# Kernel tuning notes

Measured on AMD Instinct MI355X. Metric: run time of the kernel, lower is better.

Reference implementation:

```python
"""One inference step of a 4-layer hybrid chunk-causal streaming encoder, for two request groups sharing weights.

Layer l (post-norm with DeepNorm residual: x <- LayerNorm(alpha * x + f(x)), alpha = (2*DEPTH)**0.25):
  even l : parallel head groups [RG-LRU (Griffin) | multi-head latent attention (DeepSeek-V3)]
           from ONE combined input projection, outputs concatenated into ONE output projection
  odd  l : multi-scale causal pooling mixer (PoolFormer style; channel groups pool over 2/4/8/16 frames)
  every l: 4-head cross-attention into 256 memory tokens, then squared-ReLU MLP (hidden 4*D_MODEL)
Token mixing is chunk-causal with CHUNK = 64 (MLA uses the block-causal chunk mask; the
convolution, the recurrence and the trailing pooling windows are strictly causal).

Inputs
  x_prompt         (BATCH, SEQ, D_MODEL)                    first frames of new streams, positions 0..SEQ-1
  x_sample         (DEC_BATCH, DEC_SEQ, D_MODEL)            next frames of running streams, positions PAST_LEN..
  mem_prompt       (BATCH, N_MEM, D_MODEL)                  memory tokens of the prompt group
  cache_mem_k/v    (DEPTH, DEC_BATCH, N_MEM, D_MODEL)       per-layer memory keys / values (4 heads packed in last dim)
  cache_mla_ckv    (N_EVEN, DEC_BATCH, PAST_LEN, KV_LORA)   RMS-normalised compressed KV latent
  cache_mla_kpe    (N_EVEN, DEC_BATCH, PAST_LEN, QK_ROPE)   decoupled rotary key (rotation applied)
  state_rglru_h    (N_EVEN, DEC_BATCH, LRU_WIDTH)           RG-LRU hidden state
  state_rglru_conv (N_EVEN, DEC_BATCH, CONV_WIDTH-1, LRU_WIDTH)  last pre-conv input rows
  state_pool       (N_ODD, DEC_BATCH, POOL_BUF, D_MODEL)    last 15 pooling-mixer input rows
  followed by the weights.

Returns (y_prompt, y_sample,
         p_conv (N_EVEN,BATCH,3,LRU_WIDTH), p_h (N_EVEN,BATCH,LRU_WIDTH),
         p_ckv (N_EVEN,BATCH,SEQ,KV_LORA), p_kpe (N_EVEN,BATCH,SEQ,QK_ROPE),
         p_pool (N_ODD,BATCH,POOL_BUF,D_MODEL),
         p_mem_k (DEPTH,BATCH,N_MEM,D_MODEL), p_mem_v (DEPTH,BATCH,N_MEM,D_MODEL),
         s_conv (N_EVEN,DEC_BATCH,3,LRU_WIDTH), s_h (N_EVEN,DEC_BATCH,LRU_WIDTH),
         s_ckv (N_EVEN,DEC_BATCH,DEC_SEQ,KV_LORA), s_kpe (N_EVEN,DEC_BATCH,DEC_SEQ,QK_ROPE),
         s_pool (N_ODD,DEC_BATCH,POOL_BUF,D_MODEL))
"""
import jax, jax.numpy as jnp
from jax import lax

D_MODEL = 2048
BATCH = 4
SEQ = 2048
DEPTH = 4
DEC_BATCH = 8
DEC_SEQ = 32
PAST_LEN = 1024

CHUNK = 64
N_EVEN = (DEPTH + 1) // 2
N_ODD = DEPTH // 2
LRU_WIDTH = D_MODEL // 2
LRU_HEADS = 8
LRU_BLOCK = LRU_WIDTH // LRU_HEADS
CONV_WIDTH = 4
LRU_C = 8.0
MLA_HEADS = 8
QK_NOPE = 128
QK_ROPE = 64
V_DIM = 128
Q_LORA = 512
KV_LORA = 256
ROPE_THETA = 10000.0
Q_BLOCK = 128
IN_COLS = 2 * LRU_WIDTH + Q_LORA + KV_LORA + QK_ROPE
MIX_OUT = LRU_WIDTH + MLA_HEADS * V_DIM
POOL_WINDOWS = (2, 4, 8, 16)
POOL_GROUPS = 4
POOL_GW = D_MODEL // POOL_GROUPS
POOL_BUF = 15
N_MEM = 256
MEM_HEADS = 4
MEM_HEAD_DIM = D_MODEL // MEM_HEADS
D_FF = 4 * D_MODEL
DN_ALPHA = (2.0 * DEPTH) ** 0.25
DN_BETA = (8.0 * DEPTH) ** -0.25
LN_EPS = 1e-5
RMS_EPS = 1e-6


F32 = jnp.float32


def layer_norm(x, g, b):
    xf = x.astype(F32)
    mu = jnp.mean(xf, -1, keepdims=True)
    var = jnp.mean(jnp.square(xf - mu), -1, keepdims=True)
    return ((xf - mu) * lax.rsqrt(var + LN_EPS) * g.astype(F32) + b.astype(F32)).astype(x.dtype)


def rms_norm(x, g):
    xf = x.astype(F32)
    return (xf * lax.rsqrt(jnp.mean(jnp.square(xf), -1, keepdims=True) + RMS_EPS) * g.astype(F32)).astype(x.dtype)


def rope(x, pos):
    half = QK_ROPE // 2
    inv = ROPE_THETA ** (-jnp.arange(half, dtype=F32) / half)
    ang = pos.astype(F32)[:, None] * inv[None, :]
    shape = (pos.shape[0],) + (1,) * (x.ndim - 3) + (half,)
    cos, sin = jnp.cos(ang).reshape(shape), jnp.sin(ang).reshape(shape)
    xf = x.astype(F32)
    x1, x2 = xf[..., :half], xf[..., half:]
    return jnp.concatenate([x1 * cos - x2 * sin, x1 * sin + x2 * cos], -1).astype(x.dtype)


def causal_conv(u, buf, w, b):
    full = jnp.concatenate([buf, u], axis=1)
    T = u.shape[1]
    y = b
    for k in range(CONV_WIDTH):
        y = y + w[k] * full[:, k:k + T]
    return y, full[:, full.shape[1] - (CONV_WIDTH - 1):]


def rg_lru(u, h0, ga_w, ga_b, gx_w, gx_b, lam):
    B, T, _ = u.shape
    ub = u.reshape(B, T, LRU_HEADS, LRU_BLOCK)
    r = jax.nn.sigmoid(jnp.einsum('bthi,hij->bthj', ub, ga_w) + ga_b).reshape(B, T, LRU_WIDTH)
    ig = jax.nn.sigmoid(jnp.einsum('bthi,hij->bthj', ub, gx_w) + gx_b).reshape(B, T, LRU_WIDTH)
    log_a = -LRU_C * r.astype(F32) * jax.nn.softplus(-lam.astype(F32))
    a = jnp.exp(log_a)
    bterm = jnp.sqrt(-jnp.expm1(2.0 * log_a)) * (ig * u).astype(F32)
    bterm = bterm.at[:, 0].add(a[:, 0] * h0.astype(F32))

    def combine(left, right):
        a1, b1 = left
        a2, b2 = right
        return a1 * a2, a2 * b1 + b2

    _, h = lax.associative_scan(combine, (a, bterm), axis=1)
    return h.astype(u.dtype), h[:, -1].astype(u.dtype)


def mla_attention(q_nope, q_pe, ckv, kpe, q_pos, w_uk, w_uv):
    B, Tq = q_nope.shape[:2]
    q_lat = jnp.einsum('bqhn,chn->bqhc', q_nope, w_uk)
    scale = (QK_NOPE + QK_ROPE) ** -0.5
    k_chunk = jnp.arange(ckv.shape[1]) // CHUNK

    def block(args):
        ql, qp, qpos = args
        s = jnp.einsum('bqhc,bkc->bhqk', ql, ckv) + jnp.einsum('bqhr,bkr->bhqk', qp, kpe)
        s = s.astype(F32) * scale
        mask = k_chunk[None, :] <= (qpos // CHUNK)[:, None]
        s = jnp.where(mask[None, None], s, -jnp.inf)
        p = jax.nn.softmax(s, axis=-1).astype(ckv.dtype)
        return jnp.einsum('bhqk,bkc->bqhc', p, ckv)

    if Tq > Q_BLOCK and Tq % Q_BLOCK == 0:
        nb = Tq // Q_BLOCK
        split = lambda t: jnp.moveaxis(t.reshape((B, nb, Q_BLOCK) + t.shape[2:]), 1, 0)
        o = lax.map(block, (split(q_lat), split(q_pe), q_pos.reshape(nb, Q_BLOCK)))
        o_lat = jnp.moveaxis(o, 0, 1).reshape(B, Tq, MLA_HEADS, KV_LORA)
    else:
        o_lat = block((q_lat, q_pe, q_pos))
    return jnp.einsum('bqhc,chv->bqhv', o_lat, w_uv).reshape(B, Tq, MLA_HEADS * V_DIM)


def rec_attn_mixer(x, pos, conv_buf, h0, ckv_past, kpe_past,
                   w_in, q_norm_g, w_uq, kv_norm_g, w_uk, w_uv,
                   conv_w, conv_b, ga_w, ga_b, gx_w, gx_b, lam, w_out):
    B, T, _ = x.shape
    z = x @ w_in
    o1 = LRU_WIDTH
    o2 = o1 + LRU_WIDTH
    o3 = o2 + Q_LORA
    o4 = o3 + KV_LORA
    u, gate, c_q, c_kv, k_pe = z[..., :o1], z[..., o1:o2], z[..., o2:o3], z[..., o3:o4], z[..., o4:]
    u_c, new_conv = causal_conv(u, conv_buf, conv_w, conv_b)
    h, h_last = rg_lru(u_c, h0, ga_w, ga_b, gx_w, gx_b, lam)
    rec_out = h * jax.nn.gelu(gate)
    q = (rms_norm(c_q, q_norm_g) @ w_uq).reshape(B, T, MLA_HEADS, QK_NOPE + QK_ROPE)
    q_nope, q_pe = q[..., :QK_NOPE], rope(q[..., QK_NOPE:], pos)
    ckv_new = rms_norm(c_kv, kv_norm_g)
    kpe_new = rope(k_pe, pos)
    ckv_all = jnp.concatenate([ckv_past, ckv_new], axis=1)
    kpe_all = jnp.concatenate([kpe_past, kpe_new], axis=1)
    attn_out = mla_attention(q_nope, q_pe, ckv_all, kpe_all, pos, w_uk, w_uv)
    out = jnp.concatenate([rec_out, attn_out], axis=-1) @ w_out
    return out, new_conv, h_last, ckv_new, kpe_new


def pool_mixer(x, pos, pool_buf, pool_w, pool_scale):
    B, T, D = x.shape
    full_x = jnp.concatenate([pool_buf, x], axis=1)
    full = full_x.astype(F32)
    cs = jnp.concatenate([jnp.zeros((B, 1, D), F32), jnp.cumsum(full, axis=1)], axis=1)
    end = cs[:, POOL_BUF + 1:]
    outs = []
    for g, w in enumerate(POOL_WINDOWS):
        sl = slice(g * POOL_GW, (g + 1) * POOL_GW)
        start = cs[:, POOL_BUF + 1 - w:POOL_BUF + 1 - w + T, sl]
        cnt = jnp.minimum(pos + 1, w).astype(F32)[None, :, None]
        outs.append((end[..., sl] - start) / cnt - full[:, POOL_BUF:, sl])
    d = jnp.stack(outs, axis=2).astype(x.dtype)
    y = jnp.einsum('btgi,gij->btgj', d, pool_w).reshape(B, T, D) * pool_scale
    return y, full_x[:, full_x.shape[1] - POOL_BUF:]


def cross_attention(x, mem_k, mem_v, wq, wo):
    B, T, _ = x.shape
    q = (x @ wq).reshape(B, T, MEM_HEADS, MEM_HEAD_DIM)
    k = mem_k.reshape(B, -1, MEM_HEADS, MEM_HEAD_DIM)
    v = mem_v.reshape(B, -1, MEM_HEADS, MEM_HEAD_DIM)
    s = jnp.einsum('bqhd,bkhd->bhqk', q, k).astype(F32) * (MEM_HEAD_DIM ** -0.5)
    p = jax.nn.softmax(s, axis=-1).astype(x.dtype)
    o = jnp.einsum('bhqk,bkhd->bqhd', p, v).reshape(B, T, D_MODEL)
    return o @ wo


def sq_relu_mlp(x, w_up, w_down):
    return jnp.square(jax.nn.relu(x @ w_up)) @ w_down


def trunk(x, t_past, mem_k, mem_v, conv_buf, h0, ckv_past, kpe_past, pool_buf, W):
    T = x.shape[1]
    pos = t_past + jnp.arange(T)
    convs, hs, ckvs, kpes, pools = [], [], [], [], []
    for l in range(DEPTH):
        j = l // 2
        if l % 2 == 0:
            mix, c, hh, ck, kp = rec_attn_mixer(
                x, pos, conv_buf[j], h0[j], ckv_past[j], kpe_past[j],
                W['w_in'][j], W['q_norm_g'][j], W['w_uq'][j], W['kv_norm_g'][j], W['w_uk'][j], W['w_uv'][j],
                W['conv_w'][j], W['conv_b'][j], W['gate_a_w'][j], W['gate_a_b'][j],
                W['gate_x_w'][j], W['gate_x_b'][j], W['lru_lambda'][j], W['w_out'][j])
            convs.append(c); hs.append(hh); ckvs.append(ck); kpes.append(kp)
        else:
            mix, pb = pool_mixer(x, pos, pool_buf[j], W['pool_w'][j], W['pool_scale'][j])
            pools.append(pb)
        x = layer_norm(DN_ALPHA * x + mix, W['ln_g'][l, 0], W['ln_b'][l, 0])
        x = layer_norm(DN_ALPHA * x + cross_attention(x, mem_k[l], mem_v[l], W['xa_wq'][l], W['xa_wo'][l]),
                       W['ln_g'][l, 1], W['ln_b'][l, 1])
        x = layer_norm(DN_ALPHA * x + sq_relu_mlp(x, W['mlp_up'][l], W['mlp_down'][l]),
                       W['ln_g'][l, 2], W['ln_b'][l, 2])
    return x, jnp.stack(convs), jnp.stack(hs), jnp.stack(ckvs), jnp.stack(kpes), jnp.stack(pools)


def setup_inputs(seed: int = 0) -> dict:
    key = jax.random.key(seed)
    ks = iter(jax.random.split(key, 40))
    nrm = lambda shape, scale: scale * jax.random.normal(next(ks), shape, F32)
    u = jax.random.uniform(next(ks), (N_EVEN, LRU_WIDTH), F32, 0.9, 0.999)
    s = u ** (1.0 / LRU_C)
    lru_lambda = jnp.log(s) - jnp.log1p(-s)
    return {
        'x_prompt': nrm((BATCH, SEQ, D_MODEL), 1.0),
        'x_sample': nrm((DEC_BATCH, DEC_SEQ, D_MODEL), 1.0),
        'mem_prompt': nrm((BATCH, N_MEM, D_MODEL), 1.0),
        'cache_mem_k': nrm((DEPTH, DEC_BATCH, N_MEM, D_MODEL), 1.0),
        'cache_mem_v': nrm((DEPTH, DEC_BATCH, N_MEM, D_MODEL), 1.0),
        'cache_mla_ckv': nrm((N_EVEN, DEC_BATCH, PAST_LEN, KV_LORA), 1.0),
        'cache_mla_kpe': nrm((N_EVEN, DEC_BATCH, PAST_LEN, QK_ROPE), 1.0),
        'state_rglru_h': nrm((N_EVEN, DEC_BATCH, LRU_WIDTH), 1.0),
        'state_rglru_conv': nrm((N_EVEN, DEC_BATCH, CONV_WIDTH - 1, LRU_WIDTH), 1.0),
        'state_pool': nrm((N_ODD, DEC_BATCH, POOL_BUF, D_MODEL), 1.0),
        'w_in': nrm((N_EVEN, D_MODEL, IN_COLS), D_MODEL ** -0.5),
        'q_norm_g': 1.0 + nrm((N_EVEN, Q_LORA), 0.02),
        'w_uq': nrm((N_EVEN, Q_LORA, MLA_HEADS * (QK_NOPE + QK_ROPE)), Q_LORA ** -0.5),
        'kv_norm_g': 1.0 + nrm((N_EVEN, KV_LORA), 0.02),
        'w_uk': nrm((N_EVEN, KV_LORA, MLA_HEADS, QK_NOPE), KV_LORA ** -0.5),
        'w_uv': nrm((N_EVEN, KV_LORA, MLA_HEADS, V_DIM), KV_LORA ** -0.5),
        'conv_w': nrm((N_EVEN, CONV_WIDTH, LRU_WIDTH), CONV_WIDTH ** -0.5),
        'conv_b': nrm((N_EVEN, LRU_WIDTH), 0.01),
        'gate_a_w': nrm((N_EVEN, LRU_HEADS, LRU_BLOCK, LRU_BLOCK), LRU_BLOCK ** -0.5),
        'gate_a_b': nrm((N_EVEN, LRU_HEADS, LRU_BLOCK), 0.01),
        'gate_x_w': nrm((N_EVEN, LRU_HEADS, LRU_BLOCK, LRU_BLOCK), LRU_BLOCK ** -0.5),
        'gate_x_b': nrm((N_EVEN, LRU_HEADS, LRU_BLOCK), 0.01),
        'lru_lambda': lru_lambda,
        'w_out': nrm((N_EVEN, MIX_OUT, D_MODEL), DN_BETA * MIX_OUT ** -0.5),
        'pool_w': nrm((N_ODD, POOL_GROUPS, POOL_GW, POOL_GW), DN_BETA * POOL_GW ** -0.5),
        'pool_scale': 1.0 + nrm((N_ODD, D_MODEL), 0.1),
        'xa_wq': nrm((DEPTH, D_MODEL, D_MODEL), D_MODEL ** -0.5),
        'xa_wk': nrm((DEPTH, D_MODEL, D_MODEL), D_MODEL ** -0.5),
        'xa_wv': nrm((DEPTH, D_MODEL, D_MODEL), D_MODEL ** -0.5),
        'xa_wo': nrm((DEPTH, D_MODEL, D_MODEL), DN_BETA * D_MODEL ** -0.5),
        'mlp_up': nrm((DEPTH, D_MODEL, D_FF), D_MODEL ** -0.5),
        'mlp_down': nrm((DEPTH, D_FF, D_MODEL), DN_BETA * D_FF ** -0.5),
        'ln_g': 1.0 + nrm((DEPTH, 3, D_MODEL), 0.02),
        'ln_b': nrm((DEPTH, 3, D_MODEL), 0.02),
    }


def reference(x_prompt, x_sample, mem_prompt, cache_mem_k, cache_mem_v, cache_mla_ckv, cache_mla_kpe,
              state_rglru_h, state_rglru_conv, state_pool,
              w_in, q_norm_g, w_uq, kv_norm_g, w_uk, w_uv, conv_w, conv_b,
              gate_a_w, gate_a_b, gate_x_w, gate_x_b, lru_lambda, w_out,
              pool_w, pool_scale, xa_wq, xa_wk, xa_wv, xa_wo, mlp_up, mlp_down, ln_g, ln_b):
    W = dict(w_in=w_in, q_norm_g=q_norm_g, w_uq=w_uq, kv_norm_g=kv_norm_g, w_uk=w_uk, w_uv=w_uv,
             conv_w=conv_w, conv_b=conv_b, gate_a_w=gate_a_w, gate_a_b=gate_a_b,
             gate_x_w=gate_x_w, gate_x_b=gate_x_b, lru_lambda=lru_lambda, w_out=w_out,
             pool_w=pool_w, pool_scale=pool_scale, xa_wq=xa_wq, xa_wo=xa_wo,
             mlp_up=mlp_up, mlp_down=mlp_down, ln_g=ln_g, ln_b=ln_b)
    bp = x_prompt.shape[0]
    dt = x_prompt.dtype
    p_mem_k = jnp.einsum('bmd,lde->lbme', mem_prompt, xa_wk)
    p_mem_v = jnp.einsum('bmd,lde->lbme', mem_prompt, xa_wv)
    y_prompt, p_conv, p_h, p_ckv, p_kpe, p_pool = trunk(
        x_prompt, 0, p_mem_k, p_mem_v,
        jnp.zeros((N_EVEN, bp, CONV_WIDTH - 1, LRU_WIDTH), dt),
        jnp.zeros((N_EVEN, bp, LRU_WIDTH), dt),
        jnp.zeros((N_EVEN, bp, 0, KV_LORA), dt),
        jnp.zeros((N_EVEN, bp, 0, QK_ROPE), dt),
        jnp.zeros((N_ODD, bp, POOL_BUF, D_MODEL), dt), W)
    y_sample, s_conv, s_h, s_ckv, s_kpe, s_pool = trunk(
        x_sample, cache_mla_ckv.shape[2], cache_mem_k, cache_mem_v,
        state_rglru_conv, state_rglru_h, cache_mla_ckv, cache_mla_kpe, state_pool, W)
    return (y_prompt, y_sample, p_conv, p_h, p_ckv, p_kpe, p_pool, p_mem_k, p_mem_v,
            s_conv, s_h, s_ckv, s_kpe, s_pool)
```

## Files before the change

### kernel.hip

```cpp
#include <hip/hip_runtime.h>
#include <cstdio>
#include <cstdint>

#ifndef MK_LAUNCHES
#define MK_LAUNCHES 1
#endif

#define LAS __attribute__((address_space(3)))
#define DI __device__ __forceinline__
typedef unsigned short bf16_t;
typedef short bf16x8 __attribute__((ext_vector_type(8)));
typedef short s16x4 __attribute__((ext_vector_type(4)));
typedef float f32x4 __attribute__((ext_vector_type(4)));
typedef float f32x16 __attribute__((ext_vector_type(16)));
typedef unsigned u32x4 __attribute__((ext_vector_type(4)));
typedef unsigned u32x2 __attribute__((ext_vector_type(2)));
typedef __bf16 bf2_t __attribute__((ext_vector_type(2)));
typedef float f2_t __attribute__((ext_vector_type(2)));

DI int lane_id_asm() { int l; asm volatile("v_mbcnt_lo_u32_b32 %0, -1, 0\n\tv_mbcnt_hi_u32_b32 %0, -1, %0" : "=v"(l)); return l; }
DI unsigned pk2(float lo, float hi) { f2_t v = {lo, hi}; return __builtin_bit_cast(unsigned, __builtin_convertvector(v, bf2_t)); }
DI float bflo(unsigned w) { return __uint_as_float(w << 16); }
DI float bfhi(unsigned w) { return __uint_as_float(w & 0xffff0000u); }
DI float bf2f(bf16_t b) { return __uint_as_float(((unsigned)b) << 16); }

#define XB_TMO      128
#define XB_XCNT(j)  (256  + 64 * (j))
#define XB_XSUB(j)  (1280 + 64 * (j))
#define XB_XGEN(j)  (2304 + 64 * (j))
#define XB_TOP      3328
#define XB_TOPGEN   3392
#define XCD_BAR_WORDS 3456
#define XB_SPIN_CAP (1u << 18)

__device__ __forceinline__ unsigned xb_ld(unsigned* p)              { return __hip_atomic_load(p, __ATOMIC_RELAXED, __HIP_MEMORY_SCOPE_AGENT); }
__device__ __forceinline__ unsigned xb_add(unsigned* p, unsigned v) { return __hip_atomic_fetch_add(p, v, __ATOMIC_RELAXED, __HIP_MEMORY_SCOPE_AGENT); }
__device__ __forceinline__ unsigned xb_xcc_id() { return (unsigned)__builtin_amdgcn_s_getreg((3 << 11) | 20) & 0xFu; }
#define XB_SPIN(cond, bar) do { unsigned _sp = 0; while (cond) { __builtin_amdgcn_s_sleep(1); \
    if ((++_sp & 255u) == 0u) { if (xb_ld(&(bar)[XB_TMO])) break; if (_sp > XB_SPIN_CAP) { atomicAdd(&(bar)[XB_TMO], 1u); break; } } } } while (0)

struct XcdBarrier {
    unsigned* bar; unsigned x;
    volatile LAS unsigned* st;
};
__device__ __forceinline__ XcdBarrier xcd_barrier_post(unsigned* bar, volatile LAS unsigned* st) {
    XcdBarrier b; b.bar = bar; b.x = xb_xcc_id(); b.st = st;
    if (threadIdx.x == 0) (void)xb_add(&bar[XB_XCNT(b.x)], 1u);
    return b;
}
__device__ __forceinline__ void xcd_barrier_complete(unsigned* bar, unsigned x, unsigned& nloc, unsigned& nx) {
    const unsigned G = gridDim.x * gridDim.y * gridDim.z;
    unsigned sum, cnt, mine, sp = 0u;
    for (;;) {
        sum = 0u; cnt = 0u; mine = 0u;
#pragma unroll
        for (unsigned j = 0; j < 16; ++j) { const unsigned c = xb_ld(&bar[XB_XCNT(j)]); sum += c; cnt += (c > 0u) ? 1u : 0u; mine = (j == x) ? c : mine; }
        if (sum == G) break;
        __builtin_amdgcn_s_sleep(1);
        if ((++sp & 255u) == 0u) { if (xb_ld(&bar[XB_TMO])) break; if (sp > XB_SPIN_CAP) { atomicAdd(&bar[XB_TMO], 1u); break; } }
    }
    nloc = mine > 0u ? mine : 1u; nx = cnt > 0u ? cnt : 1u;
}
__device__ __forceinline__ void xcd_barrier(const XcdBarrier& b) {
    asm volatile("s_waitcnt vmcnt(0)" ::: "memory");
    __syncthreads();
    if (threadIdx.x == 0) {
        unsigned* bar = b.bar;
        __builtin_amdgcn_s_waitcnt(0);
        unsigned nloc = b.st[0], nx = b.st[1];
        if (nloc == 0u) { xcd_barrier_complete(bar, b.x, nloc, nx); b.st[0] = nloc; b.st[1] = nx; }
        const unsigned old = xb_add(&bar[XB_XSUB(b.x)], 1u);
        const unsigned gen = old / nloc;
        if (old + 1u == (gen + 1u) * nloc) {
            __builtin_amdgcn_fence(__ATOMIC_RELEASE, "agent");
            asm volatile("s_waitcnt vmcnt(0)" ::: "memory");
            const unsigned og = xb_add(&bar[XB_TOP], 1u);
            const unsigned tg = og / nx;
            if (og + 1u == (tg + 1u) * nx) xb_add(&bar[XB_TOPGEN], 1u);
            else XB_SPIN(xb_ld(&bar[XB_TOPGEN]) == tg, bar);
            __builtin_amdgcn_fence(__ATOMIC_ACQUIRE, "agent");
            xb_add(&bar[XB_XGEN(b.x)], 1u);
            asm volatile("s_waitcnt vmcnt(0)" ::: "memory");
        } else {
            XB_SPIN(xb_ld(&bar[XB_XGEN(b.x)]) == gen, bar);
            __builtin_amdgcn_fence(__ATOMIC_ACQUIRE, "agent");
            asm volatile("s_waitcnt vmcnt(0)" ::: "memory");
        }
    }
    __syncthreads();
}

constexpr int D = 2048, RP = 8192, RS = 256, R = RP + RS, RPAD = R + 256;
constexpr int INC = 2880, INP = 3072;
constexpr int KEYS = 16640, KEYSPAD = KEYS + 64;
constexpr int DFF = 8192;
constexpr float DN_ALPHA = 1.681792830507429f;
constexpr float LN_EPS = 1e-5f, RMS_EPS = 1e-6f;
constexpr int NPH = 2 + 14 * 4;
constexpr int LDS_BYTES = 147456;
constexpr int STAGE_OFF = 0, MISC_OFF = 131072;

constexpr size_t O_Y = 0;
constexpr size_t O_PCONV = 17301504, O_PH = 17326080, O_PCKV = 17334272, O_PKPE = 21528576, O_PPOOL = 22577152;
constexpr size_t O_PMEMK = 22822912, O_PMEMV = 31211520, O_SCONV = 39600128, O_SH = 39649280, O_SCKV = 39665664, O_SKPE = 39796736, O_SPOOL = 39829504;
constexpr size_t O_END = 40321024;

constexpr size_t al(size_t x) { return (x + 255) & ~(size_t)255; }
constexpr size_t WS_CTL = 0;
constexpr size_t CTL_BYTES = 65536;
constexpr size_t WS_ROPE = WS_CTL + CTL_BYTES;
constexpr size_t WS_WIN = WS_ROPE + 2 * 2048 * 32 * 4;
constexpr size_t WS_WUQ = WS_WIN + (size_t)2 * INP * 2048 * 2;
constexpr size_t WS_WUK = WS_WUQ + (size_t)2 * 1536 * 512 * 2;
constexpr size_t WS_WUV = WS_WUK + (size_t)2 * 1024 * 256 * 2;
constexpr size_t WS_WGT = WS_WUV + (size_t)2 * 1024 * 256 * 2;
constexpr size_t WS_WOUT = WS_WGT + (size_t)2 * 2048 * 256 * 2;
constexpr size_t WS_WPOOL = WS_WOUT + (size_t)2 * 2048 * 2048 * 2;
constexpr size_t WS_WQ = WS_WPOOL + (size_t)2 * 2048 * 512 * 2;
constexpr size_t WS_WK = WS_WQ + (size_t)4 * 2048 * 2048 * 2;
constexpr size_t WS_WV = WS_WK + (size_t)4 * 2048 * 2048 * 2;
constexpr size_t WS_WO = WS_WV + (size_t)4 * 2048 * 2048 * 2;
constexpr size_t WS_WUP = WS_WO + (size_t)4 * 2048 * 2048 * 2;
constexpr size_t WS_WDN = WS_WUP + (size_t)4 * 8192 * 2048 * 2;
constexpr size_t WS_XF = WS_WDN + (size_t)4 * 8192 * 2048 * 2;
constexpr size_t WS_XB = WS_XF + (size_t)R * D * 4;
constexpr size_t WS_TB = WS_XB + (size_t)RPAD * D * 2;
constexpr size_t WS_MEMK = WS_TB + (size_t)R * D * 4;
constexpr size_t WS_MEMVT = WS_MEMK + (size_t)4 * 12 * 256 * 2048 * 2;
constexpr size_t WS_CKV = WS_MEMVT + (size_t)4 * 12 * 256 * 2048 * 2;
constexpr size_t WS_KPE = WS_CKV + (size_t)2 * KEYSPAD * 256 * 2;
constexpr size_t WS_MEMBF = WS_KPE + (size_t)2 * KEYSPAD * 64 * 2;
constexpr size_t WS_SCR = al(WS_MEMBF + (size_t)1024 * 2048 * 2);
constexpr size_t WS_ZB = WS_SCR;
constexpr size_t WS_UCB = WS_ZB + (size_t)R * INP * 2;
constexpr size_t WS_CQN = WS_UCB + (size_t)RPAD * 1024 * 2;
constexpr size_t WS_GAT = WS_CQN + (size_t)RPAD * 512 * 2;
constexpr size_t WS_Q = WS_GAT + (size_t)R * 2048 * 2;
constexpr size_t WS_KN = WS_Q + (size_t)RPAD * 1536 * 2;
constexpr size_t WS_VT = WS_KN + (size_t)KEYSPAD * 1024 * 2;
constexpr size_t WS_MIX = al(WS_VT + (size_t)1024 * KEYS * 2 + 4096);
constexpr size_t WS_SCR_END1 = WS_MIX + (size_t)RPAD * 2048 * 2;
constexpr size_t WS_QX = WS_SCR;
constexpr size_t WS_E = WS_QX + (size_t)RPAD * 2048 * 2;
constexpr size_t WS_RS4 = WS_E + (size_t)RPAD * 1024 * 2;
constexpr size_t WS_OX = WS_RS4 + (size_t)R * 16 * 4;
constexpr size_t WS_SCR_END2 = WS_OX + (size_t)RPAD * 2048 * 2;
static_assert(WS_SCR_END2 <= WS_Q, "cross scratch must stay inside the dead mixer buffers");
constexpr size_t WS_HB = WS_SCR;
constexpr size_t WS_SCR_END3 = WS_HB + (size_t)RPAD * DFF * 2;
constexpr size_t WS_END = (WS_SCR_END1 > WS_SCR_END3 ? WS_SCR_END1 : WS_SCR_END3) + 4096;
static_assert(WS_END < (1ull << 32), "GEMM operand offsets are 32-bit");

struct Params {
    const float* in[34];
    float* out;
    unsigned char* ws;
    int ph_lo, ph_hi;
};

constexpr int HTB = 128 * 64 * 2;
DI int lds_byte(int r, int c) { const int st = (r >> 4) * 2 + (c >> 5), rr = r & 15, cc = c & 31, ob = rr * 64 + cc * 2; return st * 1024 + (ob ^ (((ob >> 9) & 1) << 5)); }
DI void stage_rc(int b, int& Rr, int& C) { const int st = b / 1024, sb = b % 1024, swz = sb ^ (((sb >> 9) & 1) << 5); Rr = (st >> 1) * 16 + swz / 64; C = (st & 1) * 32 + (swz % 64) / 2; }
DI int perm32(int rho) { const int n = rho >> 4, i = rho & 15; return 8 * (i >> 2) + 4 * n + (i & 3); }

struct GUnit { unsigned A, B; long ooff; long ooff2; int r0, c0, nvalid, aux; };

template <class Epi, class Dec>
DI void gemm_phase(const int wave_id, const char* wsb, LAS unsigned char* lds, const int K, const int lda, const int ldb, const int first, const int stride, const int count, const Dec& Dc, const Epi& E) {
    const int lane = lane_id_asm(), wid = wave_id, tid = wid * 64 + lane,
               wr = wid >> 2, wc = wid & 3, fr = lane & 15, fq = lane >> 4;
    const int nt = K / 64;
    __builtin_amdgcn_s_waitcnt(0);
    if (first >= count) return;
    unsigned voffA[2], voffB[2];
#pragma unroll
    for (int i = 0; i < 2; ++i) { int Rr, C; stage_rc(tid * 16 + i * 8192, Rr, C); const int Rb = Epi::PERM ? ((Rr & ~31) + perm32(Rr & 31)) : Rr;
        voffA[i] = (unsigned)(Rr * lda + C) * 2u; voffB[i] = (unsigned)(Rb * ldb + C) * 2u; }
    const unsigned kstep = 128u;
    const unsigned hstepA = 128u * (unsigned)lda * 2u, hstepB = 128u * (unsigned)ldb * 2u;
    const unsigned ldsw = (unsigned)wid * 1024u;
    const int aoff = lds_byte(wr * 64 + fr, fq * 8), boff = lds_byte(wc * 32 + fr, fq * 8);
#define PG8_SA(b, h) (((b) * 2 + (h)) * HTB)
#define PG8_SB(b, h) ((4 + (b) * 2 + (h)) * HTB)
#define PG8_STAGE(bufoff, gbase, voff) do { _Pragma("unroll") for (int _i = 0; _i < 2; ++_i) \
        __builtin_amdgcn_global_load_lds((const unsigned*)(wsb + (size_t)(unsigned)((gbase) + (voff)[_i])), (LAS unsigned*)(lds + (bufoff) + ldsw + _i * 8192), 16, 0, 0); } while (0)
#define PG8_LDA(dst, b, h) do { _Pragma("unroll") for (int m = 0; m < 4; ++m) _Pragma("unroll") for (int k = 0; k < 2; ++k) dst[m][k] = *(const LAS bf16x8*)(lds + PG8_SA(b, h) + aoff + m * 2048 + k * 1024); } while (0)
#define PG8_LDB(dst, b, h) do { _Pragma("unroll") for (int n = 0; n < 2; ++n) _Pragma("unroll") for (int k = 0; k < 2; ++k) dst[n][k] = *(const LAS bf16x8*)(lds + PG8_SB(b, h) + boff + n * 2048 + k * 1024); } while (0)
#define PG8_MMA(ai, bj, At, Bt) do { __builtin_amdgcn_s_setprio(1); _Pragma("unroll") for (int m = 0; m < 4; ++m) _Pragma("unroll") for (int n = 0; n < 2; ++n) _Pragma("unroll") for (int k = 0; k < 2; ++k) \
        acc[ai][bj][m][n] = __builtin_amdgcn_mfma_f32_16x16x32_bf16(Bt[n][k], At[m][k], acc[ai][bj][m][n], 0, 0, 0); __builtin_amdgcn_s_setprio(0); } while (0)
#define PG8_WAIT_V(n) asm volatile("s_waitcnt vmcnt(" #n ")" ::: "memory")
#define PG8_WAIT_L(n) asm volatile("s_waitcnt lgkmcnt(" #n ")" ::: "memory")
#define PG8_BAR __builtin_amdgcn_s_barrier()
#define PG8_SCHED __builtin_amdgcn_sched_barrier(0)
    int L = first;
    unsigned cA, cB;
    { GUnit u0; Dc(L, u0); cA = u0.A; cB = u0.B; }
    f32x4 acc[2][2][4][2];
#pragma unroll
    for (int a = 0; a < 2; ++a)
#pragma unroll
        for (int b = 0; b < 2; ++b)
#pragma unroll
            for (int m = 0; m < 4; ++m)
#pragma unroll
                for (int n = 0; n < 2; ++n) acc[a][b][m][n] = (f32x4){0.f, 0.f, 0.f, 0.f};
    bf16x8 At[4][2], B0[2][2], B1[2][2];
    PG8_STAGE(PG8_SB(0, 0), cB, voffB); PG8_STAGE(PG8_SB(0, 1), cB + hstepB, voffB); PG8_STAGE(PG8_SA(0, 0), cA, voffA); PG8_STAGE(PG8_SA(0, 1), cA + hstepA, voffA);
    if (wr == 1) PG8_BAR;
    PG8_WAIT_V(2); PG8_BAR;
    PG8_STAGE(PG8_SB(1, 0), cB + kstep, voffB); PG8_STAGE(PG8_SA(1, 0), cA + kstep, voffA); PG8_STAGE(PG8_SB(1, 1), cB + hstepB + kstep, voffB);
    PG8_WAIT_V(6); PG8_BAR;
    for (;;) {
        const bool has_next = (L + stride) < count;
        unsigned nA = cA, nB = cB;
        if (has_next) { GUnit un; Dc(L + stride, un); nA = un.A; nB = un.B; }
        for (int t = 0; t < nt; t += 2) {
            const bool last = (t == nt - 2);
            const unsigned a1 = cA + (unsigned)(t + 1) * kstep;
            const unsigned a2 = last ? nA : cA + (unsigned)(t + 2) * kstep; const unsigned b2 = last ? nB : cB + (unsigned)(t + 2) * kstep;
            const unsigned a3 = a2 + kstep, b3 = b2 + kstep;
            PG8_LDB(B0, 0, 0); PG8_LDB(B1, 0, 1); PG8_SCHED; PG8_LDA(At, 0, 0); PG8_STAGE(PG8_SA(1, 1), a1 + hstepA, voffA);
            PG8_WAIT_V(8); PG8_WAIT_L(0); PG8_BAR; PG8_MMA(0, 0, At, B0); PG8_MMA(0, 1, At, B1); PG8_BAR; PG8_SCHED;
            PG8_LDA(At, 0, 1); PG8_STAGE(PG8_SB(0, 0), b2, voffB); PG8_STAGE(PG8_SB(0, 1), b2 + hstepB, voffB); PG8_STAGE(PG8_SA(0, 0), a2, voffA);
            PG8_WAIT_V(8); PG8_WAIT_L(0); PG8_BAR; PG8_MMA(1, 0, At, B0); PG8_MMA(1, 1, At, B1); PG8_BAR; PG8_SCHED;
            PG8_LDB(B0, 1, 0); PG8_LDB(B1, 1, 1); PG8_SCHED; PG8_LDA(At, 1, 0); PG8_STAGE(PG8_SA(0, 1), a2 + hstepA, voffA);
            PG8_WAIT_V(8); PG8_WAIT_L(0); PG8_BAR; PG8_MMA(0, 0, At, B0); PG8_MMA(0, 1, At, B1); PG8_BAR; PG8_SCHED;
            PG8_LDA(At, 1, 1); PG8_STAGE(PG8_SB(1, 0), b3, voffB); PG8_STAGE(PG8_SB(1, 1), b3 + hstepB, voffB); PG8_STAGE(PG8_SA(1, 0), a3, voffA);
            PG8_WAIT_V(8); PG8_WAIT_L(0); PG8_BAR; PG8_MMA(1, 0, At, B0); PG8_MMA(1, 1, At, B1); PG8_BAR; PG8_SCHED;
        }
        if (wr == 0) PG8_BAR;
        { GUnit uc; Dc(L, uc); int fr2 = fr, fq2 = fq; asm volatile("" : "+v"(fr2), "+v"(fq2)); E(acc, uc, wr, wc, fr2, fq2); }
        if (!has_next) break;
#pragma unroll
        for (int a = 0; a < 2; ++a)
#pragma unroll
            for (int b = 0; b < 2; ++b)
#pragma unroll
                for (int m = 0; m < 4; ++m)
#pragma unroll
                    for (int n = 0; n < 2; ++n) acc[a][b][m][n] = (f32x4){0.f, 0.f, 0.f, 0.f};
        cA = nA; cB = nB; L += stride;
        if (wr == 1) PG8_BAR;
    }
    PG8_WAIT_V(0);
    PG8_BAR;
#undef PG8_SA
#undef PG8_SB
#undef PG8_STAGE
#undef PG8_LDA
#undef PG8_LDB
#undef PG8_MMA
#undef PG8_WAIT_V
#undef PG8_WAIT_L
#undef PG8_BAR
#undef PG8_SCHED
}

enum { BF_PLAIN = 0, BF_SIGMOID = 1, BF_ROPE = 2, BF_EXP = 3, BF_DIV = 4, BF_RELU2 = 5 };
template <int MODE> struct EpiBF {
    static constexpr bool PERM = true;
    bf16_t* O; int ldc;
    const float* bias;
    const float* rcos; const float* rsin;
    float* rs4;
    float scale;
    DI void operator()(const f32x4 (&acc)[2][2][4][2], const GUnit& u, int wr, int wc, int fr, int fq) const {
#pragma unroll
        for (int ai = 0; ai < 2; ++ai)
#pragma unroll
            for (int m = 0; m < 4; ++m) {
                const int r = ai * 128 + wr * 64 + m * 16 + fr;
                const bool ok = r < u.nvalid;
                float rsum = 0.f, inv = 1.f; int pos = 0;
                if (MODE == BF_DIV) { const f32x4 p = *(const f32x4*)(rs4 + ((size_t)(u.r0 + r) * 4 + u.aux) * 4); inv = 1.0f / ((p[0] + p[1]) + (p[2] + p[3])); }
                if (MODE == BF_ROPE) { const int gr = u.r0 + r; pos = gr < RP ? (gr & 2047) : 1024 + ((gr - RP) & 31); }
#pragma unroll
                for (int bj = 0; bj < 2; ++bj) {
                    const int c = bj * 128 + wc * 32 + fq * 8;
                    f32x4 v0 = acc[ai][bj][m][0], v1 = acc[ai][bj][m][1];
                    if (MODE == BF_SIGMOID) {
                        const f32x4 b0 = *(const f32x4*)(bias + u.c0 + c), b1 = *(const f32x4*)(bias + u.c0 + c + 4);
#pragma unroll
                        for (int j = 0; j < 4; ++j) { v0[j] = 1.0f / (1.0f + __expf(-(v0[j] + b0[j]))); v1[j] = 1.0f / (1.0f + __expf(-(v1[j] + b1[j]))); }
                    }
                    if (MODE == BF_ROPE) {
                        const int dd = (u.c0 + c) % 192;
                        if (dd >= 128) {
                            const int i0 = (dd - 128) >> 1;
                            const f32x4 cs = *(const f32x4*)(rcos + pos * 32 + i0), sn = *(const f32x4*)(rsin + pos * 32 + i0);
                            const float a0 = v0[0] * cs[0] - v0[1] * sn[0], a1 = v0[0] * sn[0] + v0[1] * cs[0];
                            const float a2 = v0[2] * cs[1] - v0[3] * sn[1], a3 = v0[2] * sn[1] + v0[3] * cs[1];
                            const float b0 = v1[0] * cs[2] - v1[1] * sn[2], b1 = v1[0] * sn[2] + v1[1] * cs[2];
                            const float b2 = v1[2] * cs[3] - v1[3] * sn[3], b3 = v1[2] * sn[3] + v1[3] * cs[3];
                            v0 = (f32x4){a0, a1, a2, a3}; v1 = (f32x4){b0, b1, b2, b3};
                        }
                    }
                    if (MODE == BF_EXP) {
#pragma unroll
                        for (int j = 0; j < 4; ++j) { v0[j] = __expf(v0[j] * scale); v1[j] = __expf(v1[j] * scale); }
                        rsum += ((v0[0] + v0[1]) + (v0[2] + v0[3])) + ((v1[0] + v1[1]) + (v1[2] + v1[3]));
                    }
                    if (MODE == BF_DIV) { v0 *= inv; v1 *= inv; }
                    if (MODE == BF_RELU2) {
#pragma unroll
                        for (int j = 0; j < 4; ++j) { const float a = fmaxf(v0[j], 0.f), b = fmaxf(v1[j], 0.f); v0[j] = a * a; v1[j] = b * b; }
                    }
                    u32x4 w; w.x = pk2(v0[0], v0[1]); w.y = pk2(v0[2], v0[3]); w.z = pk2(v1[0], v1[1]); w.w = pk2(v1[2], v1[3]);
                    if (ok) *(u32x4*)(O + u.ooff + (size_t)r * ldc + c) = w;
                }
                if (MODE == BF_EXP) {
                    rsum += __shfl_xor(rsum, 16); rsum += __shfl_xor(rsum, 32);
                    if (fq == 0 && ok) rs4[((size_t)(u.r0 + r) * 4 + u.aux) * 4 + wc] = rsum;
                }
                asm volatile("" ::: "memory");
            }
    }
};
enum { F_RESID = 0, F_MEMKV = 1 };
template <int MODE> struct EpiF32 {
    static constexpr bool PERM = false;
    float* O; int ldc;
    const float* X;
    const float* scale;
    bf16_t* O2; int ldc2;
    DI void operator()(const f32x4 (&acc)[2][2][4][2], const GUnit& u, int wr, int wc, int fr, int fq) const {
#pragma unroll
        for (int ai = 0; ai < 2; ++ai)
#pragma unroll
            for (int m = 0; m < 4; ++m) {
                const int r = ai * 128 + wr * 64 + m * 16 + fr;
#pragma unroll
                for (int bj = 0; bj < 2; ++bj)
#pragma unroll
                    for (int n = 0; n < 2; ++n) {
                        const int c = bj * 128 + wc * 32 + n * 16 + fq * 4;
                        const size_t off = (size_t)u.ooff + (size_t)r * ldc + c;
                        f32x4 v = acc[ai][bj][m][n];
                        if (MODE == F_RESID) {
                            const f32x4 x = *(const f32x4*)(X + off);
                            if (scale) v *= *(const f32x4*)(scale + u.c0 + c);
                            v = x * DN_ALPHA + v;
                            *(f32x4*)(O + off) = v;
                        } else {
                            *(f32x4*)(O + off) = v;
                            if (u.ooff2 >= 0) { u32x2 w; w.x = pk2(v[0], v[1]); w.y = pk2(v[2], v[3]); *(u32x2*)(O2 + (size_t)u.ooff2 + (size_t)r * ldc2 + c) = w; }
                        }
                    }
                asm volatile("" ::: "memory");
            }
    }
};

DI void tile_of(int u, int nM, int nN, int& pm, int& pn) {
    const int nig = 8 * nN; const int gid = u / nig; const int fm = gid * 8; const int gsz = (nM - fm) < 8 ? (nM - fm) : 8; const int w = u - gid * nig; pm = fm + w % gsz; pn = w / gsz; }
struct DecDense {
    unsigned A, B; int lda, ldb, ldc, nM, nN, grp, acw;
    DI void operator()(int L, GUnit& u) const { int pm, pn; tile_of(L, nM, nN, pm, pn);
        u.A = A + (unsigned)(pm * 256 * lda + (pn / grp) * acw) * 2u; u.B = B + (unsigned)(pn * 256 * ldb) * 2u;
        u.ooff = (long)pm * 256 * ldc + (long)pn * 256; u.ooff2 = -1; u.r0 = pm * 256; u.c0 = pn * 256; u.nvalid = 256; u.aux = 0; }
};
struct DecMemKV {
    unsigned mem, wk, wv;
    DI void operator()(int L, GUnit& u) const { const int which = L >> 5, t = L & 31, l = which >> 1, kv = which & 1, pm = t & 3, pn = t >> 2;
        u.A = mem + (unsigned)(pm * 256 * 2048) * 2u; u.B = (kv ? wv : wk) + (unsigned)(l * 2048 * 2048 + pn * 256 * 2048) * 2u;
        u.ooff = (long)(kv ? O_PMEMV : O_PMEMK) + (long)l * 2097152 + (long)pm * 256 * 2048 + pn * 256;
        u.ooff2 = kv ? -1 : ((long)(l * 12 + pm) * 256 * 2048 + pn * 256);
        u.r0 = pm * 256; u.c0 = pn * 256; u.nvalid = 256; u.aux = 0; }
};
struct DecMemVT {
    unsigned wv, mem;
    DI void operator()(int L, GUnit& u) const { const int l = L >> 5, t = L & 31, pm = t & 7, pn = t >> 3;
        u.A = wv + (unsigned)(l * 2048 * 2048 + pm * 256 * 2048) * 2u; u.B = mem + (unsigned)(pn * 256 * 2048) * 2u;
        u.ooff = ((long)(l * 12 + pn) * 2048 + pm * 256) * 256; u.ooff2 = -1; u.r0 = pm * 256; u.c0 = 0; u.nvalid = 256; u.aux = 0; }
};
struct DecXS {
    unsigned qx, memk;
    DI void operator()(int L, GUnit& u) const {
        int sg, h, r0, nv;
        if (L < 128) { const int panel = L & 7, bh = L >> 3; h = bh & 3; sg = bh >> 2; r0 = sg * 2048 + panel * 256; nv = 256; }
        else { const int s = L - 128; h = s & 3; const int b = s >> 2; sg = 4 + b; r0 = RP + b * 32; nv = 32; }
        u.A = qx + (unsigned)(r0 * 2048 + h * 512) * 2u; u.B = memk + (unsigned)(sg * 256 * 2048 + h * 512) * 2u;
        u.ooff = (long)r0 * 1024 + h * 256; u.ooff2 = -1; u.r0 = r0; u.c0 = 0; u.nvalid = nv; u.aux = h; }
};
struct DecXPV {
    unsigned e, memvt;
    DI void operator()(int L, GUnit& u) const {
        int sg, h, half, r0, nv;
        if (L < 256) { const int panel = L & 7, x = L >> 3; half = x & 1; h = (x >> 1) & 3; sg = x >> 3; r0 = sg * 2048 + panel * 256; nv = 256; }
        else { const int s = L - 256; half = s & 1; h = (s >> 1) & 3; const int b = s >> 3; sg = 4 + b; r0 = RP + b * 32; nv = 32; }
        u.A = e + (unsigned)(r0 * 1024 + h * 256) * 2u; u.B = memvt + (unsigned)((sg * 2048 + h * 512 + half * 256) * 256) * 2u;
        u.ooff = (long)r0 * 2048 + h * 512 + half * 256; u.ooff2 = -1; u.r0 = r0; u.c0 = h * 512 + half * 256; u.nvalid = nv; u.aux = h; }
};

DI int first_of(int vcu, int G, int off) { int f = vcu - (off % G); return f < 0 ? f + G : f; }

struct Frame {
    LAS unsigned char* lds;
    int tid, lane, wave, G, vcu;
};
DI Frame refresh(const Frame& F0) { Frame F = F0; F.lane = lane_id_asm(); F.tid = F.wave * 64 + F.lane; return F; }

DI int uq_rowmap(int n) { const int h = n / 192, d = n - h * 192; if (d < 128) return n; const int e = d - 128; return h * 192 + 128 + 2 * (e & 31) + (e >> 5); }
DI void tr_job(const Frame& F, int& off, const float* src, int lds_, int K, int N, bf16_t* dst, int ldd, int dcol0, int rowmap) {
    LAS float* tile = (LAS float*)(F.lds + STAGE_OFF);
    const int tK = K / 128, tN = N / 128, nt = tK * tN;
    for (int t = first_of(F.vcu, F.G, off); t < nt; t += F.G) {
        const int tk = t / tN, tn = t - tk * tN;
        const float* s = src + (size_t)(tk * 128) * lds_ + tn * 128;
#pragma unroll
        for (int i = 0; i < 8; ++i) { const int idx = F.tid + i * 512; const int rr = idx >> 5, c4 = (idx & 31) * 4;
            const f32x4 v = *(const f32x4*)(s + (size_t)rr * lds_ + c4);
            tile[rr * 129 + c4 + 0] = v[0]; tile[rr * 129 + c4 + 1] = v[1]; tile[rr * 129 + c4 + 2] = v[2]; tile[rr * 129 + c4 + 3] = v[3]; }
        __syncthreads();
#pragma unroll
        for (int i = 0; i < 4; ++i) { const int idx = F.tid + i * 512; const int n = idx >> 4, k8 = (idx & 15) * 8;
            u32x4 w;
            w.x = pk2(tile[(k8 + 0) * 129 + n], tile[(k8 + 1) * 129 + n]); w.y = pk2(tile[(k8 + 2) * 129 + n], tile[(k8 + 3) * 129 + n]);
            w.z = pk2(tile[(k8 + 4) * 129 + n], tile[(k8 + 5) * 129 + n]); w.w = pk2(tile[(k8 + 6) * 129 + n], tile[(k8 + 7) * 129 + n]);
            const int ng = tn * 128 + n; const int nr = rowmap ? uq_rowmap(ng) : ng;
            *(u32x4*)(dst + (size_t)nr * ldd + dcol0 + tk * 128 + k8) = w; }
        __syncthreads();
    }
    off += nt;
}
DI void cvt_job(const Frame& F, const float* src, bf16_t* dst, float* dstf, size_t n) {
    const size_t n4 = n >> 2;
    for (size_t i = (size_t)F.vcu * 512 + F.tid; i < n4; i += (size_t)F.G * 512) {
        const f32x4 v = *(const f32x4*)(src + i * 4);
        u32x2 w; w.x = pk2(v[0], v[1]); w.y = pk2(v[2], v[3]);
        *(u32x2*)(dst + i * 4) = w;
        if (dstf) *(f32x4*)(dstf + i * 4) = v;
    }
}
DI void zero_job(const Frame& F, void* dst, size_t bytes) {
    const size_t n = bytes >> 4;
    for (size_t i = (size_t)F.vcu * 512 + F.tid; i < n; i += (size_t)F.G * 512) ((u32x4*)dst)[i] = (u32x4){0u, 0u, 0u, 0u};
}

DI void p0_prologue(const Frame& F0, const Params& p) {
    const Frame F = refresh(F0);
    unsigned char* ws = p.ws;
    int off = 0;
    for (int j = 0; j < 2; ++j) {
        tr_job(F, off, p.in[10] + (size_t)j * 2048 * INC, INC, 2048, 2816, (bf16_t*)(ws + WS_WIN) + (size_t)j * INP * 2048, 2048, 0, 0);
        tr_job(F, off, p.in[12] + (size_t)j * 512 * 1536, 1536, 512, 1536, (bf16_t*)(ws + WS_WUQ) + (size_t)j * 1536 * 512, 512, 0, 1);
        tr_job(F, off, p.in[14] + (size_t)j * 256 * 1024, 1024, 256, 1024, (bf16_t*)(ws + WS_WUK) + (size_t)j * 1024 * 256, 256, 0, 0);
        tr_job(F, off, p.in[15] + (size_t)j * 256 * 1024, 1024, 256, 1024, (bf16_t*)(ws + WS_WUV) + (size_t)j * 1024 * 256, 256, 0, 0);
        for (int h = 0; h < 8; ++h) {
            bf16_t* g = (bf16_t*)(ws + WS_WGT) + (size_t)j * 2048 * 256 + (size_t)h * 256 * 256;
            tr_job(F, off, p.in[18] + ((size_t)j * 8 + h) * 128 * 128, 128, 128, 128, g, 256, (h & 1) * 128, 0);
            tr_job(F, off, p.in[20] + ((size_t)j * 8 + h) * 128 * 128, 128, 128, 128, g + 128 * 256, 256, (h & 1) * 128, 0);
        }
        tr_job(F, off, p.in[23] + (size_t)j * 2048 * 2048, 2048, 2048, 2048, (bf16_t*)(ws + WS_WOUT) + (size_t)j * 2048 * 2048, 2048, 0, 0);
        for (int g = 0; g < 4; ++g)
            tr_job(F, off, p.in[24] + ((size_t)j * 4 + g) * 512 * 512, 512, 512, 512, (bf16_t*)(ws + WS_WPOOL) + (size_t)j * 2048 * 512 + (size_t)g * 512 * 512, 512, 0, 0);
    }
    for (int l = 0; l < 4; ++l) {
        tr_job(F, off, p.in[26] + (size_t)l * 2048 * 2048, 2048, 2048, 2048, (bf16_t*)(ws + WS_WQ) + (size_t)l * 2048 * 2048, 2048, 0, 0);
        tr_job(F, off, p.in[27] + (size_t)l * 2048 * 2048, 2048, 2048, 2048, (bf16_t*)(ws + WS_WK) + (size_t)l * 2048 * 2048, 2048, 0, 0);
        tr_job(F, off, p.in[28] + (size_t)l * 2048 * 2048, 2048, 2048, 2048, (bf16_t*)(ws + WS_WV) + (size_t)l * 2048 * 2048, 2048, 0, 0);
        tr_job(F, off, p.in[29] + (size_t)l * 2048 * 2048, 2048, 2048, 2048, (bf16_t*)(ws + WS_WO) + (size_t)l * 2048 * 2048, 2048, 0, 0);
        tr_job(F, off, p.in[30] + (size_t)l * 2048 * 8192, 8192, 2048, 8192, (bf16_t*)(ws + WS_WUP) + (size_t)l * 8192 * 2048, 2048, 0, 0);
        tr_job(F, off, p.in[31] + (size_t)l * 8192 * 2048, 2048, 8192, 2048, (bf16_t*)(ws + WS_WDN) + (size_t)l * 2048 * 8192, 8192, 0, 0);
        for (int b = 0; b < 8; ++b)
            tr_job(F, off, p.in[4] + ((size_t)l * 8 + b) * 256 * 2048, 2048, 256, 2048, (bf16_t*)(ws + WS_MEMVT) + ((size_t)l * 12 + 4 + b) * 2048 * 256, 256, 0, 0);
        cvt_job(F, p.in[3] + (size_t)l * 8 * 256 * 2048, (bf16_t*)(ws + WS_MEMK) + ((size_t)l * 12 + 4) * 256 * 2048, nullptr, (size_t)8 * 256 * 2048);
    }
    for (int j = 0; j < 2; ++j) {
        const float* src = p.in[10] + (size_t)j * 2048 * INC; bf16_t* dst = (bf16_t*)(ws + WS_WIN) + (size_t)j * INP * 2048;
        for (int i = F.vcu * 512 + F.tid; i < 64 * 2048; i += F.G * 512) { const int k = i >> 6, n = 2816 + (i & 63); dst[(size_t)n * 2048 + k] = (bf16_t)(pk2(src[(size_t)k * INC + n], 0.f) & 0xffffu); }
        zero_job(F, dst + (size_t)INC * 2048, (size_t)(INP - INC) * 2048 * 2);
        bf16_t* g = (bf16_t*)(ws + WS_WGT) + (size_t)j * 2048 * 256;
        for (int i = F.vcu * 512 + F.tid; i < 2048 * 16; i += F.G * 512) { const int row = i >> 4, c8 = (i & 15) * 8; const int h = row >> 8; *(u32x4*)(g + (size_t)row * 256 + (1 - (h & 1)) * 128 + c8) = (u32x4){0u, 0u, 0u, 0u}; }
    }
    cvt_job(F, p.in[0], (bf16_t*)(ws + WS_XB), (float*)(ws + WS_XF), (size_t)RP * D);
    cvt_job(F, p.in[1], (bf16_t*)(ws + WS_XB) + (size_t)RP * D, (float*)(ws + WS_XF) + (size_t)RP * D, (size_t)RS * D);
    cvt_job(F, p.in[2], (bf16_t*)(ws + WS_MEMBF), nullptr, (size_t)1024 * 2048);
    for (int j = 0; j < 2; ++j) {
        bf16_t* ck = (bf16_t*)(ws + WS_CKV) + (size_t)j * KEYSPAD * 256; bf16_t* kp = (bf16_t*)(ws + WS_KPE) + (size_t)j * KEYSPAD * 64;
        const float* sck = p.in[5] + (size_t)j * 8 * 1024 * 256; const float* skp = p.in[6] + (size_t)j * 8 * 1024 * 64;
        for (int i = F.vcu * 512 + F.tid; i < 8 * 1024 * 64; i += F.G * 512) {
            const int row = i >> 6, c4 = (i & 63) * 4, b = row >> 10, t = row & 1023;
            const f32x4 v = *(const f32x4*)(sck + (size_t)row * 256 + c4); u32x2 w; w.x = pk2(v[0], v[1]); w.y = pk2(v[2], v[3]);
            *(u32x2*)(ck + (size_t)(RP + b * 1056 + t) * 256 + c4) = w; }
        for (int i = F.vcu * 512 + F.tid; i < 8 * 1024 * 32; i += F.G * 512) {
            const int row = i >> 5, ii = i & 31, b = row >> 10, t = row & 1023;
            const float x1 = skp[(size_t)row * 64 + ii], x2 = skp[(size_t)row * 64 + 32 + ii];
            *(unsigned*)(kp + (size_t)(RP + b * 1056 + t) * 64 + 2 * ii) = pk2(x1, x2); }
    }
    { float* gb = (float*)(ws + WS_CTL + 32768);
      for (int i = F.vcu * 512 + F.tid; i < 2 * 2048; i += F.G * 512) { const int jj = i >> 11, h = (i >> 8) & 7, e = i & 255;
          gb[i] = e < 128 ? p.in[19][((size_t)jj * 8 + h) * 128 + e] : p.in[21][((size_t)jj * 8 + h) * 128 + (e - 128)]; } }
    { float* rc = (float*)(ws + WS_ROPE); float* rsn = rc + 2048 * 32;
      for (int i = F.vcu * 512 + F.tid; i < 2048 * 32; i += F.G * 512) { const int pos = i >> 5, ii = i & 31;
          const float inv = powf(10000.0f, -(float)ii / 32.0f); const float ang = (float)pos * inv; rc[i] = (float)cos((double)ang); rsn[i] = (float)sin((double)ang); } }
}

DI void ln_phase(const Frame& F0, const float* tb, const float* g, const float* b, float* xf, bf16_t* xb) {
    const Frame F = refresh(F0);
    for (int r = F.vcu * 8 + F.wave; r < R; r += F.G * 8) {
        const float* src = tb + (size_t)r * D;
        f32x4 v[8]; float s = 0.f;
#pragma unroll
        for (int i = 0; i < 8; ++i) { v[i] = *(const f32x4*)(src + (i * 64 + F.lane) * 4); s += (v[i][0] + v[i][1]) + (v[i][2] + v[i][3]); }
#pragma unroll
        for (int o = 32; o >= 1; o >>= 1) s += __shfl_xor(s, o);
        const float mu = s * (1.0f / D); float q = 0.f;
#pragma unroll
        for (int i = 0; i < 8; ++i) { const f32x4 d = v[i] - mu; q += (d[0] * d[0] + d[1] * d[1]) + (d[2] * d[2] + d[3] * d[3]); }
#pragma unroll
        for (int o = 32; o >= 1; o >>= 1) q += __shfl_xor(q, o);
        const float rstd = rsqrtf(q * (1.0f / D) + LN_EPS);
#pragma unroll
        for (int i = 0; i < 8; ++i) { const int c = (i * 64 + F.lane) * 4;
            const f32x4 gg = *(const f32x4*)(g + c), bb = *(const f32x4*)(b + c);
            const f32x4 o = (v[i] - mu) * rstd * gg + bb;
            *(f32x4*)(xf + (size_t)r * D + c) = o;
            u32x2 w; w.x = pk2(o[0], o[1]); w.y = pk2(o[2], o[3]); *(u32x2*)(xb + (size_t)r * D + c) = w; }
    }
}

DI void e2_phase(const Frame& F0, const Params& p, int j) {
    const Frame F = refresh(F0);
    unsigned char* ws = p.ws;
    const bf16_t* zb = (const bf16_t*)(ws + WS_ZB);
    bf16_t* ucb = (bf16_t*)(ws + WS_UCB); bf16_t* cqn = (bf16_t*)(ws + WS_CQN);
    bf16_t* ckv = (bf16_t*)(ws + WS_CKV) + (size_t)j * KEYSPAD * 256; bf16_t* kpe = (bf16_t*)(ws + WS_KPE) + (size_t)j * KEYSPAD * 64;
    const float* rc = (const float*)(ws + WS_ROPE); const float* rsn = rc + 2048 * 32;
    const float* cw = p.in[16] + (size_t)j * 4 * 1024; const float* cb = p.in[17] + (size_t)j * 1024;
    const float* qg = p.in[11] + (size_t)j * 512; const float* kg = p.in[13] + (size_t)j * 256;
    const float* cst = p.in[8] + (size_t)j * 8 * 3 * 1024;
    const int lane = F.lane;
    for (int r = F.vcu * 8 + F.wave; r < R; r += F.G * 8) {
        const bool smp = r >= RP; const int b = smp ? ((r - RP) >> 5) : (r >> 11); const int t = smp ? ((r - RP) & 31) : (r & 2047);
        const int pos = smp ? 1024 + t : t; const int T = smp ? 32 : 2048;
        const bf16_t* zr = zb + (size_t)r * INP;
#pragma unroll
        for (int g = 0; g < 2; ++g) {
            const int c = g * 512 + lane * 8;
            float uu[4][8];
#pragma unroll
            for (int k = 0; k < 4; ++k) {
                const int tt = t - 3 + k;
                if (tt >= 0) { const u32x4 w = *(const u32x4*)(zr + (long)(k - 3) * INP + c);
                    uu[k][0] = bflo(w.x); uu[k][1] = bfhi(w.x); uu[k][2] = bflo(w.y); uu[k][3] = bfhi(w.y); uu[k][4] = bflo(w.z); uu[k][5] = bfhi(w.z); uu[k][6] = bflo(w.w); uu[k][7] = bfhi(w.w); }
                else if (smp) { const float* s = cst + ((size_t)b * 3 + (3 + tt)) * 1024 + c; const f32x4 a = *(const f32x4*)s, bq = *(const f32x4*)(s + 4);
                    uu[k][0] = a[0]; uu[k][1] = a[1]; uu[k][2] = a[2]; uu[k][3] = a[3]; uu[k][4] = bq[0]; uu[k][5] = bq[1]; uu[k][6] = bq[2]; uu[k][7] = bq[3]; }
                else {
#pragma unroll
                    for (int e = 0; e < 8; ++e) uu[k][e] = 0.f; }
            }
            float o[8];
#pragma unroll
            for (int e = 0; e < 8; ++e) o[e] = cb[c + e];
#pragma unroll
            for (int k = 0; k < 4; ++k)
#pragma unroll
                for (int e = 0; e < 8; ++e) o[e] += cw[k * 1024 + c + e] * uu[k][e];
            u32x4 w; w.x = pk2(o[0], o[1]); w.y = pk2(o[2], o[3]); w.z = pk2(o[4], o[5]); w.w = pk2(o[6], o[7]);
            *(u32x4*)(ucb + (size_t)r * 1024 + c) = w;
            if (t >= T - 3) {
                float* dst = smp ? (p.out + O_SCONV + (((size_t)j * 8 + b) * 3 + (t - (T - 3))) * 1024 + c) : (p.out + O_PCONV + (((size_t)j * 4 + b) * 3 + (t - (T - 3))) * 1024 + c);
                *(f32x4*)dst = (f32x4){uu[3][0], uu[3][1], uu[3][2], uu[3][3]}; *(f32x4*)(dst + 4) = (f32x4){uu[3][4], uu[3][5], uu[3][6], uu[3][7]};
            }
        }
        {
            const u32x4 w = *(const u32x4*)(zr + 2048 + lane * 8);
            float x[8] = {bflo(w.x), bfhi(w.x), bflo(w.y), bfhi(w.y), bflo(w.z), bfhi(w.z), bflo(w.w), bfhi(w.w)};
            float ss = 0.f;
#pragma unroll
            for (int e = 0; e < 8; ++e) ss += x[e] * x[e];
#pragma unroll
            for (int o = 32; o >= 1; o >>= 1) ss += __shfl_xor(ss, o);
            const float rs = rsqrtf(ss * (1.0f / 512.0f) + RMS_EPS);
            const f32x4 g0 = *(const f32x4*)(qg + lane * 8), g1 = *(const f32x4*)(qg + lane * 8 + 4);
            u32x4 ow; ow.x = pk2(x[0] * rs * g0[0], x[1] * rs * g0[1]); ow.y = pk2(x[2] * rs * g0[2], x[3] * rs * g0[3]);
            ow.z = pk2(x[4] * rs * g1[0], x[5] * rs * g1[1]); ow.w = pk2(x[6] * rs * g1[2], x[7] * rs * g1[3]);
            *(u32x4*)(cqn + (size_t)r * 512 + lane * 8) = ow;
        }
        const size_t krow = smp ? (size_t)(RP + b * 1056 + 1024 + t) : (size_t)r;
        {
            const u32x2 w = *(const u32x2*)(zr + 2560 + lane * 4);
            float x[4] = {bflo(w.x), bfhi(w.x), bflo(w.y), bfhi(w.y)};
            float ss = (x[0] * x[0] + x[1] * x[1]) + (x[2] * x[2] + x[3] * x[3]);
#pragma unroll
            for (int o = 32; o >= 1; o >>= 1) ss += __shfl_xor(ss, o);
            const float rs = rsqrtf(ss * (1.0f / 256.0f) + RMS_EPS);
            const f32x4 g0 = *(const f32x4*)(kg + lane * 4);
            const f32x4 o = (f32x4){x[0] * rs * g0[0], x[1] * rs * g0[1], x[2] * rs * g0[2], x[3] * rs * g0[3]};
            float* dst = smp ? (p.out + O_SCKV + (((size_t)j * 8 + b) * 32 + t) * 256 + lane * 4) : (p.out + O_PCKV + (((size_t)j * 4 + b) * 2048 + t) * 256 + lane * 4);
            *(f32x4*)dst = o;
            u32x2 ow; ow.x = pk2(o[0], o[1]); ow.y = pk2(o[2], o[3]); *(u32x2*)(ckv + krow * 256 + lane * 4) = ow;
        }
        if (lane < 32) {
            const float x1 = bf2f(zr[2816 + lane]), x2 = bf2f(zr[2816 + 32 + lane]);
            const float cs = rc[pos * 32 + lane], sn = rsn[pos * 32 + lane];
            const float o1 = x1 * cs - x2 * sn, o2 = x1 * sn + x2 * cs;
            float* dst = smp ? (p.out + O_SKPE + (((size_t)j * 8 + b) * 32 + t) * 64) : (p.out + O_PKPE + (((size_t)j * 4 + b) * 2048 + t) * 64);
            dst[lane] = o1; dst[32 + lane] = o2;
            *(unsigned*)(kpe + krow * 64 + 2 * lane) = pk2(o1, o2);
        }
    }
}

DI float gelu_tanh(float x) { const float y = 0.7978845608028654f * (x + 0.044715f * x * x * x); const float e = __expf(2.0f * y); const float th = 1.0f - 2.0f / (e + 1.0f); return 0.5f * x * (1.0f + th); }
DI void scan_phase(const Frame& F0, const Params& p, int j) {
    const Frame F = refresh(F0);
    unsigned char* ws = p.ws;
    const bf16_t* zb = (const bf16_t*)(ws + WS_ZB); const bf16_t* ucb = (const bf16_t*)(ws + WS_UCB); const bf16_t* gat = (const bf16_t*)(ws + WS_GAT);
    bf16_t* mix = (bf16_t*)(ws + WS_MIX);
    const float* lam = p.in[22] + (size_t)j * 1024;
    LAS float* sA = (LAS float*)(F.lds + STAGE_OFF); LAS float* sB = sA + 512;
    for (int task = F.vcu; task < 272; task += F.G) {
        if (task < 256) {
            const int b = task >> 6, cbk = task & 63, seg = F.tid >> 4, ch = cbk * 16 + (F.tid & 15);
            const float clam = -8.0f * log1pf(expf(-lam[ch]));
            const size_t row0 = (size_t)b * 2048 + seg * 64;
            const bf16_t* pr = gat + row0 * 2048 + (ch >> 7) * 256 + (ch & 127);
            const bf16_t* pu = ucb + row0 * 1024 + ch;
            float h = 0.f, Aacc = 1.f;
#pragma unroll 8
            for (int s = 0; s < 64; ++s) {
                const float rr = bf2f(pr[(size_t)s * 2048]), ig = bf2f(pr[(size_t)s * 2048 + 128]), u = bf2f(pu[(size_t)s * 1024]);
                const float la = clam * rr, a = __expf(la), mult = sqrtf(-expm1f(2.0f * la));
                h = a * h + mult * (ig * u); Aacc *= a;
            }
            sA[seg * 16 + (F.tid & 15)] = Aacc; sB[seg * 16 + (F.tid & 15)] = h;
            __syncthreads();
            float hin = 0.f;
            for (int s2 = 0; s2 < seg; ++s2) hin = sA[s2 * 16 + (F.tid & 15)] * hin + sB[s2 * 16 + (F.tid & 15)];
            h = hin;
            const bf16_t* pg = zb + row0 * INP + 1024 + ch;
            bf16_t* po = mix + row0 * 2048 + ch;
#pragma unroll 8
            for (int s = 0; s < 64; ++s) {
                const float rr = bf2f(pr[(size_t)s * 2048]), ig = bf2f(pr[(size_t)s * 2048 + 128]), u = bf2f(pu[(size_t)s * 1024]), gt = bf2f(pg[(size_t)s * INP]);
                const float la = clam * rr, a = __expf(la), mult = sqrtf(-expm1f(2.0f * la));
                h = a * h + mult * (ig * u);
                po[(size_t)s * 2048] = (bf16_t)(pk2(h * gelu_tanh(gt), 0.f) & 0xffffu);
            }
            if (seg == 31) p.out[O_PH + ((size_t)j * 4 + b) * 1024 + ch] = h;
            __syncthreads();
        } else {
            const int s0 = task - 256, b = s0 >> 1, ch = (s0 & 1) * 512 + F.tid;
            const float clam = -8.0f * log1pf(expf(-lam[ch]));
            const size_t row0 = (size_t)RP + b * 32;
            const bf16_t* pr = gat + row0 * 2048 + (ch >> 7) * 256 + (ch & 127);
            const bf16_t* pu = ucb + row0 * 1024 + ch;
            const bf16_t* pg = zb + row0 * INP + 1024 + ch;
            bf16_t* po = mix + row0 * 2048 + ch;
            float h = p.in[7][((size_t)j * 8 + b) * 1024 + ch];
#pragma unroll 8
            for (int s = 0; s < 32; ++s) {
                const float rr = bf2f(pr[(size_t)s * 2048]), ig = bf2f(pr[(size_t)s * 2048 + 128]), u = bf2f(pu[(size_t)s * 1024]), gt = bf2f(pg[(size_t)s * INP]);
                const float la = clam * rr, a = __expf(la), mult = sqrtf(-expm1f(2.0f * la));
                h = a * h + mult * (ig * u);
                po[(size_t)s * 2048] = (bf16_t)(pk2(h * gelu_tanh(gt), 0.f) & 0xffffu);
            }
            p.out[O_SH + ((size_t)j * 8 + b) * 1024 + ch] = h;
        }
    }
}

constexpr int AT_KROW = 400, AT_VROW = 136, AT_KBYTES = 64 * AT_KROW, AT_VBYTES = 128 * AT_VROW, AT_BUF = 44032;
DI void attn_phase(const Frame& F0, const Params& p, int j) {
    const Frame F = refresh(F0);
    unsigned char* ws = p.ws;
    const bf16_t* Q = (const bf16_t*)(ws + WS_Q); const bf16_t* Kn = (const bf16_t*)(ws + WS_KN); const bf16_t* VT = (const bf16_t*)(ws + WS_VT);
    const bf16_t* kpe = (const bf16_t*)(ws + WS_KPE) + (size_t)j * KEYSPAD * 64;
    bf16_t* mix = (bf16_t*)(ws + WS_MIX);
    const int tid = F.tid, w = F.wave, lane = F.lane, r32 = lane & 31, hf = lane >> 5;
    for (int slot = F.vcu; slot < 512; slot += F.G) {
        const int item = slot < 256 ? slot : 767 - slot;
        if (item >= 320) continue;
        int h, qrow0, kb0, ntiles, my_tiles, nkeys;
        if (item < 256) { const int qb = 7 - (item >> 5), rem = item & 31, b = rem >> 3; h = rem & 7;
            qrow0 = b * 2048 + qb * 256 + w * 32; kb0 = b * 2048; ntiles = qb * 4 + 4; my_tiles = qb * 4 + (w >> 1) + 1; nkeys = ntiles * 64; }
        else { const int s = item - 256, b = s >> 3; h = s & 7; qrow0 = RP + b * 32; kb0 = RP + b * 1056; ntiles = 17; my_tiles = (w == 0) ? 17 : 0; nkeys = 1056; }
        bf16x8 qf[12];
        if (my_tiles > 0) {
#pragma unroll
            for (int ks = 0; ks < 12; ++ks) qf[ks] = *(const bf16x8*)(Q + (size_t)(qrow0 + r32) * 1536 + h * 192 + ks * 16 + hf * 8);
        } else {
#pragma unroll
            for (int ks = 0; ks < 12; ++ks) qf[ks] = (bf16x8){0, 0, 0, 0, 0, 0, 0, 0};
        }
        u32x4 kreg[3], vreg[2];
#define AT_LOAD_TILE(kt_) do { \
            _Pragma("unroll") for (int i_ = 0; i_ < 3; ++i_) { const int q_ = tid + 512 * i_; const int key_ = q_ / 24, part_ = q_ - key_ * 24; \
                int kk_ = (kt_) * 64 + key_; kk_ = kk_ < nkeys ? kk_ : nkeys - 1; const size_t krow_ = (size_t)kb0 + kk_; \
                const bf16_t* src_ = part_ < 16 ? (Kn + krow_ * 1024 + h * 128 + part_ * 8) : (kpe + krow_ * 64 + (part_ - 16) * 8); \
                kreg[i_] = *(const u32x4*)src_; } \
            _Pragma("unroll") for (int i_ = 0; i_ < 2; ++i_) { const int q_ = tid + 512 * i_; const int dv_ = q_ >> 3, part_ = q_ & 7; \
                int kc_ = (kt_) * 64 + part_ * 8; kc_ = kc_ <= nkeys - 8 ? kc_ : nkeys - 8; \
                vreg[i_] = *(const u32x4*)(VT + (size_t)(h * 128 + dv_) * KEYS + kb0 + kc_); } } while (0)
#define AT_STORE_TILE(buf_) do { \
            LAS unsigned char* kb_ = F.lds + STAGE_OFF + (buf_) * AT_BUF; LAS unsigned char* vb_ = kb_ + AT_KBYTES; \
            _Pragma("unroll") for (int i_ = 0; i_ < 3; ++i_) { const int q_ = tid + 512 * i_; const int key_ = q_ / 24, part_ = q_ - key_ * 24; *(LAS u32x4*)(kb_ + key_ * AT_KROW + part_ * 16) = kreg[i_]; } \
            _Pragma("unroll") for (int i_ = 0; i_ < 2; ++i_) { const int q_ = tid + 512 * i_; const int dv_ = q_ >> 3, part_ = q_ & 7; \
                *(LAS u32x2*)(vb_ + dv_ * AT_VROW + part_ * 16) = (u32x2){vreg[i_].x, vreg[i_].y}; *(LAS u32x2*)(vb_ + dv_ * AT_VROW + part_ * 16 + 8) = (u32x2){vreg[i_].z, vreg[i_].w}; } } while (0)
        f32x16 o[4];
#pragma unroll
        for (int d = 0; d < 4; ++d)
#pragma unroll
            for (int i = 0; i < 16; ++i) o[d][i] = 0.f;
        float m_run = -INFINITY, l_run = 0.f;
        AT_LOAD_TILE(0); AT_STORE_TILE(0);
        __syncthreads();
        for (int kt = 0; kt < ntiles; ++kt) {
            const int buf = kt & 1;
            if (kt + 1 < ntiles) AT_LOAD_TILE(kt + 1);
            if (kt < my_tiles) {
                const LAS unsigned char* kb = F.lds + STAGE_OFF + buf * AT_BUF; const LAS unsigned char* vb = kb + AT_KBYTES;
                f32x16 s0, s1;
#pragma unroll
                for (int i = 0; i < 16; ++i) { s0[i] = 0.f; s1[i] = 0.f; }
#pragma unroll
                for (int ks = 0; ks < 12; ++ks) {
                    const bf16x8 a0 = *(const LAS bf16x8*)(kb + r32 * AT_KROW + ks * 32 + hf * 16);
                    const bf16x8 a1 = *(const LAS bf16x8*)(kb + (32 + r32) * AT_KROW + ks * 32 + hf * 16);
                    s0 = __builtin_amdgcn_mfma_f32_32x32x16_bf16(a0, qf[ks], s0, 0, 0, 0);
                    s1 = __builtin_amdgcn_mfma_f32_32x32x16_bf16(a1, qf[ks], s1, 0, 0, 0);
                }
                const float sc = 0.07216878364870322f * 1.4426950408889634f;
                const bool tail = (kt * 64 + 64) > nkeys;
                float mx = -INFINITY;
#pragma unroll
                for (int i = 0; i < 16; ++i) {
                    const int key0 = kt * 64 + (i & 3) + 8 * (i >> 2) + 4 * hf;
                    float a = s0[i] * sc, bq = s1[i] * sc;
                    if (tail) { if (key0 >= nkeys) a = -INFINITY; if (key0 + 32 >= nkeys) bq = -INFINITY; }
                    s0[i] = a; s1[i] = bq; mx = fmaxf(mx, fmaxf(a, bq));
                }
                mx = fmaxf(mx, __shfl_xor(mx, 32));
                const float m_new = fmaxf(m_run, mx);
                const float alpha = __builtin_amdgcn_exp2f(m_run - m_new);
                float ls = 0.f;
#pragma unroll
                for (int i = 0; i < 16; ++i) { s0[i] = __builtin_amdgcn_exp2f(s0[i] - m_new); s1[i] = __builtin_amdgcn_exp2f(s1[i] - m_new); ls += s0[i] + s1[i]; }
                l_run = l_run * alpha + ls; m_run = m_new;
#pragma unroll
                for (int d = 0; d < 4; ++d)
#pragma unroll
                    for (int i = 0; i < 16; ++i) o[d][i] *= alpha;
#pragma unroll
                for (int s = 0; s < 4; ++s) {
                    u32x4 pw;
                    if (s < 2) { const int e = (s & 1) * 8; pw.x = pk2(s0[e + 0], s0[e + 1]); pw.y = pk2(s0[e + 2], s0[e + 3]); pw.z = pk2(s0[e + 4], s0[e + 5]); pw.w = pk2(s0[e + 6], s0[e + 7]); }
                    else { const int e = (s & 1) * 8; pw.x = pk2(s1[e + 0], s1[e + 1]); pw.y = pk2(s1[e + 2], s1[e + 3]); pw.z = pk2(s1[e + 4], s1[e + 5]); pw.w = pk2(s1[e + 6], s1[e + 7]); }
                    const bf16x8 pf = __builtin_bit_cast(bf16x8, pw);
#pragma unroll
                    for (int d = 0; d < 4; ++d) {
                        const LAS unsigned char* va = vb + (d * 32 + r32) * AT_VROW + (s * 16 + 4 * hf) * 2;
                        const s16x4 lo = *(const LAS s16x4*)va, hi = *(const LAS s16x4*)(va + 16);
                        const bf16x8 vf = __builtin_shufflevector(lo, hi, 0, 1, 2, 3, 4, 5, 6, 7);
                        o[d] = __builtin_amdgcn_mfma_f32_32x32x16_bf16(vf, pf, o[d], 0, 0, 0);
                    }
                }
            }
            if (kt + 1 < ntiles) AT_STORE_TILE(buf ^ 1);
            __syncthreads();
        }
        if (my_tiles > 0) {
            const float l = l_run + __shfl_xor(l_run, 32);
            const float inv = 1.0f / l;
            bf16_t* orow = mix + (size_t)(qrow0 + r32) * 2048 + 1024 + h * 128;
#pragma unroll
            for (int d = 0; d < 4; ++d)
#pragma unroll
                for (int g = 0; g < 4; ++g) {
                    u32x2 wv; wv.x = pk2(o[d][4 * g + 0] * inv, o[d][4 * g + 1] * inv); wv.y = pk2(o[d][4 * g + 2] * inv, o[d][4 * g + 3] * inv);
                    *(u32x2*)(orow + d * 32 + 8 * g + 4 * hf) = wv;
                }
        }
    }
}

DI void pool_phase(const Frame& F0, const Params& p, int j) {
    const Frame F = refresh(F0);
    unsigned char* ws = p.ws;
    const float* xf = (const float*)(ws + WS_XF); bf16_t* pd = (bf16_t*)(ws + WS_MIX);
    const float* pst = p.in[9] + (size_t)j * 8 * 15 * 2048;
    const int c = F.tid * 4, grp = c >> 9, wlen = 2 << grp;
    for (int sgm = F.vcu; sgm < 264; sgm += F.G) {
        const int r0 = sgm * 32; const bool smp = r0 >= RP; const int b = smp ? ((r0 - RP) >> 5) : (r0 >> 11); const int t0 = smp ? 0 : (r0 & 2047);
        const int T = smp ? 32 : 2048;
#define POOL_FULL(tt_) (((tt_) >= 0) ? *(const f32x4*)(xf + (size_t)(r0 - t0 + (tt_)) * D + c) : (smp ? *(const f32x4*)(pst + ((size_t)b * 15 + (15 + (tt_))) * 2048 + c) : (f32x4){0.f, 0.f, 0.f, 0.f}))
        f32x4 s = (f32x4){0.f, 0.f, 0.f, 0.f};
        for (int k = 1; k < wlen; ++k) { const int tt0 = t0 - k; s += POOL_FULL(tt0); }
        for (int i = 0; i < 32; ++i) {
            const int t = t0 + i; const size_t r = (size_t)r0 + i;
            const f32x4 x = *(const f32x4*)(xf + r * D + c);
            s += x;
            const int pos = smp ? 1024 + t : t; const int cnt = (pos + 1) < wlen ? (pos + 1) : wlen;
            const f32x4 dd = s * (1.0f / (float)cnt) - x;
            u32x2 w; w.x = pk2(dd[0], dd[1]); w.y = pk2(dd[2], dd[3]); *(u32x2*)(pd + r * D + c) = w;
            { const int tt1 = t - wlen + 1; s -= POOL_FULL(tt1); }
            if (t >= T - 15) {
                float* dst = smp ? (p.out + O_SPOOL + (((size_t)j * 8 + b) * 15 + (t - (T - 15))) * 2048 + c) : (p.out + O_PPOOL + (((size_t)j * 4 + b) * 15 + (t - (T - 15))) * 2048 + c);
                *(f32x4*)dst = x;
            }
        }
    }
}

__global__ void __launch_bounds__(512, 2) mk_fwd(Params p) {
    extern __shared__ __attribute__((aligned(16))) unsigned char lds_raw[];
    Frame F;
    F.lds = (LAS unsigned char*)lds_raw;
    F.tid = threadIdx.x; F.lane = F.tid & 63; F.wave = __builtin_amdgcn_readfirstlane(F.tid >> 6);
    F.G = gridDim.x; { const int bx = blockIdx.x; F.vcu = (F.G % 8 == 0) ? (bx % 8) * (F.G / 8) + bx / 8 : bx; }
    volatile LAS unsigned* MISC = (volatile LAS unsigned*)(F.lds + MISC_OFF);
    if (F.tid < 16) MISC[F.tid] = 0u;
    __syncthreads();
    unsigned char* ws = p.ws;
    XcdBarrier bar; bar.bar = (unsigned*)(ws + WS_CTL); bar.x = 0; bar.st = MISC;
    const bool multi = (p.ph_hi - p.ph_lo) > 1;
    if (multi) bar = xcd_barrier_post((unsigned*)(ws + WS_CTL), MISC);
    bool did = false;
    const int lo = p.ph_lo, hi = p.ph_hi;
#define PHASE(id) if (lo <= (id) && (id) < hi && ((did ? (xcd_barrier(bar), 0) : 0), did = true, __builtin_amdgcn_s_waitcnt(0), true))
    LAS unsigned char* stage = F.lds + STAGE_OFF;
    const int G = F.G, vcu = F.vcu;

    bf16_t* xb = (bf16_t*)(ws + WS_XB); float* xf = (float*)(ws + WS_XF); float* tb = (float*)(ws + WS_TB);

    PHASE(0) { p0_prologue(F, p); }

    PHASE(1) {
        const bf16_t* membf = (const bf16_t*)(ws + WS_MEMBF);
        { DecMemKV dc{(unsigned)WS_MEMBF, (unsigned)WS_WK, (unsigned)WS_WV};
          EpiF32<F_MEMKV> ep{p.out, 2048, nullptr, nullptr, (bf16_t*)(ws + WS_MEMK), 2048};
          gemm_phase(F.wave, (const char*)ws, stage, 2048, 2048, 2048, first_of(vcu, G, 0), G, 256, dc, ep); }
        { DecMemVT dc{(unsigned)WS_WV, (unsigned)WS_MEMBF};
          EpiBF<BF_PLAIN> ep{(bf16_t*)(ws + WS_MEMVT), 256, nullptr, nullptr, nullptr, nullptr, 0.f};
          gemm_phase(F.wave, (const char*)ws, stage, 2048, 2048, 2048, first_of(vcu, G, 256), G, 128, dc, ep); }
    }

    for (int l = 0; l < 4; ++l) {
        const int j = l >> 1, base = 2 + 14 * l;
        const float* lng = p.in[32] + (size_t)l * 3 * D; const float* lnb = p.in[33] + (size_t)l * 3 * D;
        if ((l & 1) == 0) {
            PHASE(base + 0) {
                DecDense dc{(unsigned)WS_XB, (unsigned)(WS_WIN + (size_t)(j * INP * 2048) * 2), 2048, 2048, INP, 33, 12, 1 << 20, 0};
                EpiBF<BF_PLAIN> ep{(bf16_t*)(ws + WS_ZB), INP, nullptr, nullptr, nullptr, nullptr, 0.f};
                gemm_phase(F.wave, (const char*)ws, stage, 2048, 2048, 2048, first_of(vcu, G, 0), G, 33 * 12, dc, ep);
            }
            PHASE(base + 1) { e2_phase(F, p, j); }
            PHASE(base + 2) {
                int off = 0;
                {
                    DecDense dc{(unsigned)WS_UCB, (unsigned)(WS_WGT + (size_t)(j * 2048 * 256) * 2), 1024, 256, 2048, 33, 8, 2, 256};
                    EpiBF<BF_SIGMOID> ep{(bf16_t*)(ws + WS_GAT), 2048, (const float*)(ws + WS_CTL + 32768) + (size_t)j * 2048, nullptr, nullptr, nullptr, 0.f};
                    gemm_phase(F.wave, (const char*)ws, stage, 256, 1024, 256, first_of(vcu, G, off), G, 33 * 8, dc, ep); off += 33 * 8;
                }
                {
                    DecDense dc{(unsigned)WS_CQN, (unsigned)(WS_WUQ + (size_t)(j * 1536 * 512) * 2), 512, 512, 1536, 33, 6, 1 << 20, 0};
                    EpiBF<BF_ROPE> ep{(bf16_t*)(ws + WS_Q), 1536, nullptr, (const float*)(ws + WS_ROPE), (const float*)(ws + WS_ROPE) + 2048 * 32, nullptr, 0.f};
                    gemm_phase(F.wave, (const char*)ws, stage, 512, 512, 512, first_of(vcu, G, off), G, 33 * 6, dc, ep); off += 33 * 6;
                }
                {
                    DecDense dc{(unsigned)(WS_CKV + (size_t)(j * KEYSPAD * 256) * 2), (unsigned)(WS_WUK + (size_t)(j * 1024 * 256) * 2), 256, 256, 1024, 65, 4, 1 << 20, 0};
                    EpiBF<BF_PLAIN> ep{(bf16_t*)(ws + WS_KN), 1024, nullptr, nullptr, nullptr, nullptr, 0.f};
                    gemm_phase(F.wave, (const char*)ws, stage, 256, 256, 256, first_of(vcu, G, off), G, 65 * 4, dc, ep); off += 65 * 4;
                }
                {
                    DecDense dc{(unsigned)(WS_WUV + (size_t)(j * 1024 * 256) * 2), (unsigned)(WS_CKV + (size_t)(j * KEYSPAD * 256) * 2), 256, 256, KEYS, 4, 65, 1 << 20, 0};
                    EpiBF<BF_PLAIN> ep{(bf16_t*)(ws + WS_VT), KEYS, nullptr, nullptr, nullptr, nullptr, 0.f};
                    gemm_phase(F.wave, (const char*)ws, stage, 256, 256, 256, first_of(vcu, G, off), G, 4 * 65, dc, ep); off += 4 * 65;
                }
            }
            PHASE(base + 3) { scan_phase(F, p, j); __syncthreads(); attn_phase(F, p, j); }
            PHASE(base + 4) {
                DecDense dc{(unsigned)WS_MIX, (unsigned)(WS_WOUT + (size_t)(j * 2048 * 2048) * 2), 2048, 2048, 2048, 33, 8, 1 << 20, 0};
                EpiF32<F_RESID> ep{tb, 2048, xf, nullptr, nullptr, 0};
                gemm_phase(F.wave, (const char*)ws, stage, 2048, 2048, 2048, first_of(vcu, G, 0), G, 33 * 8, dc, ep);
            }
            PHASE(base + 5) { ln_phase(F, tb, lng, lnb, xf, xb); }
        } else {
            PHASE(base + 0) { pool_phase(F, p, j); }
            PHASE(base + 1) {
                DecDense dc{(unsigned)WS_MIX, (unsigned)(WS_WPOOL + (size_t)(j * 2048 * 512) * 2), 2048, 512, 2048, 33, 8, 2, 512};
                EpiF32<F_RESID> ep{tb, 2048, xf, p.in[25] + (size_t)j * 2048, nullptr, 0};
                gemm_phase(F.wave, (const char*)ws, stage, 512, 2048, 512, first_of(vcu, G, 0), G, 33 * 8, dc, ep);
            }
            PHASE(base + 2) { ln_phase(F, tb, lng, lnb, xf, xb); }
        }
        PHASE(base + 6) {
            DecDense dc{(unsigned)WS_XB, (unsigned)(WS_WQ + (size_t)(l * 2048 * 2048) * 2), 2048, 2048, 2048, 33, 8, 1 << 20, 0};
            EpiBF<BF_PLAIN> ep{(bf16_t*)(ws + WS_QX), 2048, nullptr, nullptr, nullptr, nullptr, 0.f};
            gemm_phase(F.wave, (const char*)ws, stage, 2048, 2048, 2048, first_of(vcu, G, 0), G, 33 * 8, dc, ep);
        }
        PHASE(base + 7) {
            DecXS dc{(unsigned)WS_QX, (unsigned)(WS_MEMK + (size_t)(l * 12 * 256 * 2048) * 2)};
            EpiBF<BF_EXP> ep{(bf16_t*)(ws + WS_E), 1024, nullptr, nullptr, nullptr, (float*)(ws + WS_RS4), 0.044194173824159216f};
            gemm_phase(F.wave, (const char*)ws, stage, 512, 2048, 2048, first_of(vcu, G, 0), G, 160, dc, ep);
        }
        PHASE(base + 8) {
            DecXPV dc{(unsigned)WS_E, (unsigned)(WS_MEMVT + (size_t)(l * 12 * 2048 * 256) * 2)};
            EpiBF<BF_DIV> ep{(bf16_t*)(ws + WS_OX), 2048, nullptr, nullptr, nullptr, (float*)(ws + WS_RS4), 0.f};
            gemm_phase(F.wave, (const char*)ws, stage, 256, 1024, 256, first_of(vcu, G, 0), G, 320, dc, ep);
        }
        PHASE(base + 9) {
            DecDense dc{(unsigned)WS_OX, (unsigned)(WS_WO + (size_t)(l * 2048 * 2048) * 2), 2048, 2048, 2048, 33, 8, 1 << 20, 0};
            EpiF32<F_RESID> ep{tb, 2048, xf, nullptr, nullptr, 0};
            gemm_phase(F.wave, (const char*)ws, stage, 2048, 2048, 2048, first_of(vcu, G, 0), G, 33 * 8, dc, ep);
        }
        PHASE(base + 10) { ln_phase(F, tb, lng + D, lnb + D, xf, xb); }
        PHASE(base + 11) {
            DecDense dc{(unsigned)WS_XB, (unsigned)(WS_WUP + (size_t)(l * 8192 * 2048) * 2), 2048, 2048, DFF, 33, 32, 1 << 20, 0};
            EpiBF<BF_RELU2> ep{(bf16_t*)(ws + WS_HB), DFF, nullptr, nullptr, nullptr, nullptr, 0.f};
            gemm_phase(F.wave, (const char*)ws, stage, 2048, 2048, 2048, first_of(vcu, G, 0), G, 33 * 32, dc, ep);
        }
        PHASE(base + 12) {
            DecDense dc{(unsigned)WS_HB, (unsigned)(WS_WDN + (size_t)(l * 2048 * 8192) * 2), DFF, DFF, 2048, 33, 8, 1 << 20, 0};
            EpiF32<F_RESID> ep{tb, 2048, xf, nullptr, nullptr, 0};
            gemm_phase(F.wave, (const char*)ws, stage, DFF, DFF, DFF, first_of(vcu, G, 0), G, 33 * 8, dc, ep);
        }
        PHASE(base + 13) { ln_phase(F, tb, lng + 2 * D, lnb + 2 * D, (l == 3) ? (p.out + O_Y) : xf, xb); }
    }
#undef PHASE
}

extern "C" void kernel_launch(void* const* d_in, const int* in_sizes, int n_in, void* d_out, int out_size, void* d_ws, size_t ws_size, hipStream_t stream) {
    static int grid = 0;
    if (grid == 0) {
        if (n_in != 34 || (size_t)out_size != O_END || ws_size < WS_END) {
            fprintf(stderr, "kernel_launch: expected 34 inputs, %zu outputs, >= %zu bytes of workspace; got %d, %d, %zu; nothing launched\n", (size_t)O_END, (size_t)WS_END, n_in, out_size, ws_size);
            grid = -1; return; }
        int dev = 0, cus = 0, per_cu = 0;
        if (hipGetDevice(&dev) != hipSuccess || hipDeviceGetAttribute(&cus, hipDeviceAttributeMultiprocessorCount, dev) != hipSuccess) { grid = -1; return; }
        if (hipFuncSetAttribute((const void*)mk_fwd, hipFuncAttributeMaxDynamicSharedMemorySize, LDS_BYTES) != hipSuccess) { fprintf(stderr, "kernel_launch: hipFuncSetAttribute failed\n"); grid = -1; return; }
        if (hipOccupancyMaxActiveBlocksPerMultiprocessor(&per_cu, (const void*)mk_fwd, 512, LDS_BYTES) != hipSuccess || per_cu < 1) {
            fprintf(stderr, "kernel_launch: occupancy query reports %d workgroups per CU\n", per_cu); }
        (void)hipGetLastError();
        grid = cus;
    }
    if (grid < 0) return;
    if (hipMemsetAsync((char*)d_ws + WS_CTL, 0, 32768, stream) != hipSuccess) { fprintf(stderr, "kernel_launch: memset failed\n"); return; }
    Params p{};
    for (int i = 0; i < 34; ++i) p.in[i] = (const float*)d_in[i];
    p.out = (float*)d_out; p.ws = (unsigned char*)d_ws;
#if MK_LAUNCHES == 1
    p.ph_lo = 0; p.ph_hi = NPH;
    hipLaunchKernelGGL(mk_fwd, dim3(grid), dim3(512), LDS_BYTES, stream, p);
#else
    for (int ph = 0; ph < NPH; ++ph) { p.ph_lo = ph; p.ph_hi = ph + 1; hipLaunchKernelGGL(mk_fwd, dim3(grid), dim3(512), LDS_BYTES, stream, p); }
#endif
    const hipError_t le = hipPeekAtLastError();
    if (le != hipSuccess) fprintf(stderr, "kernel_launch: launch failed: %s\n", hipGetErrorName(le));
}
```

Measured before the change: 5.856 ms.

## Split-K decode row tiles, defer weight transposes into GEMM tails, pipeline converts

The GEMMs that feed residual outputs now handle the small decode row block with split-K units. Their partial sums go to an fp32 slab and are reduced inside the LayerNorm phase, instead of one long 256-row tile that has few valid rows. Per-layer weight transposes move out of the prologue into a table-driven, double-buffered routine. That routine runs on the CUs that sit idle in the tail of the previous layer's Q and MLP-up GEMMs. The fp32-to-bf16 conversion loop is also unrolled four-wide, and PROBE_DUP macros are added so phases can be repeated for timing. The trade-off is extra workspace and slab traffic, plus more complex scheduling and more state in the GEMM decode path.

```diff
diff --git a/kernel.hip b/kernel.hip
--- a/kernel.hip
+++ b/kernel.hip
@@ -2,6 +2,10 @@
 #include <cstdio>
 #include <cstdint>
 
+#ifndef PROBE_DUP
+#define PROBE_DUP 0
+#endif
+#define DUP(g) for (int rep_ = 0; rep_ < (((PROBE_DUP) >> (g)) & 1) + 1; ++rep_)
 #ifndef MK_LAUNCHES
 #define MK_LAUNCHES 1
 #endif
@@ -148,7 +152,8 @@
 static_assert(WS_SCR_END2 <= WS_Q, "cross scratch must stay inside the dead mixer buffers");
 constexpr size_t WS_HB = WS_SCR;
 constexpr size_t WS_SCR_END3 = WS_HB + (size_t)RPAD * DFF * 2;
-constexpr size_t WS_END = (WS_SCR_END1 > WS_SCR_END3 ? WS_SCR_END1 : WS_SCR_END3) + 4096;
+constexpr size_t WS_SLAB = al((WS_SCR_END1 > WS_SCR_END3 ? WS_SCR_END1 : WS_SCR_END3) + 4096);
+constexpr size_t WS_END = WS_SLAB + (size_t)32 * 256 * 2048 * 4 + 4096;
 static_assert(WS_END < (1ull << 32), "GEMM operand offsets are 32-bit");
 
 struct Params {
@@ -163,13 +168,12 @@
 DI void stage_rc(int b, int& Rr, int& C) { const int st = b / 1024, sb = b % 1024, swz = sb ^ (((sb >> 9) & 1) << 5); Rr = (st >> 1) * 16 + swz / 64; C = (st & 1) * 32 + (swz % 64) / 2; }
 DI int perm32(int rho) { const int n = rho >> 4, i = rho & 15; return 8 * (i >> 2) + 4 * n + (i & 3); }
 
-struct GUnit { unsigned A, B; long ooff; long ooff2; int r0, c0, nvalid, aux; };
+struct GUnit { unsigned A, B; long ooff; long ooff2; int r0, c0, nvalid, aux, nt, kind; };
 
 template <class Epi, class Dec>
-DI void gemm_phase(const int wave_id, const char* wsb, LAS unsigned char* lds, const int K, const int lda, const int ldb, const int first, const int stride, const int count, const Dec& Dc, const Epi& E) {
+DI void gemm_phase(const int wave_id, const char* wsb, LAS unsigned char* lds, const int lda, const int ldb, const int first, const int stride, const int count, const Dec& Dc, const Epi& E) {
     const int lane = lane_id_asm(), wid = wave_id, tid = wid * 64 + lane,
                wr = wid >> 2, wc = wid & 3, fr = lane & 15, fq = lane >> 4;
-    const int nt = K / 64;
     __builtin_amdgcn_s_waitcnt(0);
     if (first >= count) return;
     unsigned voffA[2], voffB[2];
@@ -193,8 +197,8 @@
 #define PG8_BAR __builtin_amdgcn_s_barrier()
 #define PG8_SCHED __builtin_amdgcn_sched_barrier(0)
     int L = first;
-    unsigned cA, cB;
-    { GUnit u0; Dc(L, u0); cA = u0.A; cB = u0.B; }
+    unsigned cA, cB; int nt;
+    { GUnit u0; Dc(L, u0); cA = u0.A; cB = u0.B; nt = u0.nt; }
     f32x4 acc[2][2][4][2];
 #pragma unroll
     for (int a = 0; a < 2; ++a)
@@ -212,8 +216,8 @@
     PG8_WAIT_V(6); PG8_BAR;
     for (;;) {
         const bool has_next = (L + stride) < count;
-        unsigned nA = cA, nB = cB;
-        if (has_next) { GUnit un; Dc(L + stride, un); nA = un.A; nB = un.B; }
+        unsigned nA = cA, nB = cB; int nnt = nt;
+        if (has_next) { GUnit un; Dc(L + stride, un); nA = un.A; nB = un.B; nnt = un.nt; }
         for (int t = 0; t < nt; t += 2) {
             const bool last = (t == nt - 2);
             const unsigned a1 = cA + (unsigned)(t + 1) * kstep;
@@ -239,7 +243,7 @@
                 for (int m = 0; m < 4; ++m)
 #pragma unroll
                     for (int n = 0; n < 2; ++n) acc[a][b][m][n] = (f32x4){0.f, 0.f, 0.f, 0.f};
-        cA = nA; cB = nB; L += stride;
+        cA = nA; cB = nB; nt = nnt; L += stride;
         if (wr == 1) PG8_BAR;
     }
     PG8_WAIT_V(0);
@@ -264,7 +268,21 @@
     const float* rcos; const float* rsin;
     float* rs4;
     float scale;
+    float* slab;
     DI void operator()(const f32x4 (&acc)[2][2][4][2], const GUnit& u, int wr, int wc, int fr, int fq) const {
+        if (u.kind) {
+#pragma unroll
+            for (int ai = 0; ai < 2; ++ai)
+#pragma unroll
+                for (int m = 0; m < 4; ++m) {
+                    const int r = ai * 128 + wr * 64 + m * 16 + fr;
+#pragma unroll
+                    for (int bj = 0; bj < 2; ++bj) { const int c = bj * 128 + wc * 32 + fq * 8; float* dst = slab + u.ooff + (size_t)r * ldc + c;
+                        *(f32x4*)dst = acc[ai][bj][m][0]; *(f32x4*)(dst + 4) = acc[ai][bj][m][1]; }
+                    asm volatile("" ::: "memory");
+                }
+            return;
+        }
 #pragma unroll
         for (int ai = 0; ai < 2; ++ai)
 #pragma unroll
@@ -323,6 +341,7 @@
     const float* X;
     const float* scale;
     bf16_t* O2; int ldc2;
+    float* slab;
     DI void operator()(const f32x4 (&acc)[2][2][4][2], const GUnit& u, int wr, int wc, int fr, int fq) const {
 #pragma unroll
         for (int ai = 0; ai < 2; ++ai)
@@ -337,10 +356,9 @@
                         const size_t off = (size_t)u.ooff + (size_t)r * ldc + c;
                         f32x4 v = acc[ai][bj][m][n];
                         if (MODE == F_RESID) {
-                            const f32x4 x = *(const f32x4*)(X + off);
                             if (scale) v *= *(const f32x4*)(scale + u.c0 + c);
-                            v = x * DN_ALPHA + v;
-                            *(f32x4*)(O + off) = v;
+                            if (u.kind) { *(f32x4*)(slab + off) = v; }
+                            else { const f32x4 x = *(const f32x4*)(X + off); v = x * DN_ALPHA + v; *(f32x4*)(O + off) = v; }
                         } else {
                             *(f32x4*)(O + off) = v;
                             if (u.ooff2 >= 0) { u32x2 w; w.x = pk2(v[0], v[1]); w.y = pk2(v[2], v[3]); *(u32x2*)(O2 + (size_t)u.ooff2 + (size_t)r * ldc2 + c) = w; }
@@ -354,10 +372,16 @@
 DI void tile_of(int u, int nM, int nN, int& pm, int& pn) {
     const int nig = 8 * nN; const int gid = u / nig; const int fm = gid * 8; const int gsz = (nM - fm) < 8 ? (nM - fm) : 8; const int w = u - gid * nig; pm = fm + w % gsz; pn = w / gsz; }
 struct DecDense {
-    unsigned A, B; int lda, ldb, ldc, nM, nN, grp, acw;
-    DI void operator()(int L, GUnit& u) const { int pm, pn; tile_of(L, nM, nN, pm, pn);
-        u.A = A + (unsigned)(pm * 256 * lda + (pn / grp) * acw) * 2u; u.B = B + (unsigned)(pn * 256 * ldb) * 2u;
-        u.ooff = (long)pm * 256 * ldc + (long)pn * 256; u.ooff2 = -1; u.r0 = pm * 256; u.c0 = pn * 256; u.nvalid = 256; u.aux = 0; }
+    unsigned A, B; int lda, ldb, ldc, nM, nN, grp, acw, K, ns, ks;
+    DI void operator()(int L, GUnit& u) const {
+        const int nd = nM * nN;
+        if (L < nd) { int pm, pn; tile_of(L, nM, nN, pm, pn);
+            u.A = A + (unsigned)(pm * 256 * lda + (pn / grp) * acw) * 2u; u.B = B + (unsigned)(pn * 256 * ldb) * 2u;
+            u.ooff = (long)pm * 256 * ldc + (long)pn * 256; u.ooff2 = -1; u.r0 = pm * 256; u.c0 = pn * 256; u.nvalid = 256; u.aux = 0; u.nt = K >> 6; u.kind = 0; }
+        else { const int q = L - nd, sl = q / nN, pn = q - sl * nN;
+            u.A = A + (unsigned)(RP * lda + (pn / grp) * acw + sl * ks) * 2u; u.B = B + (unsigned)(pn * 256 * ldb + sl * ks) * 2u;
+            u.ooff = (long)sl * 256 * ldc + (long)pn * 256; u.ooff2 = -1; u.r0 = RP; u.c0 = pn * 256; u.nvalid = 256; u.aux = 0; u.nt = ks >> 6; u.kind = 1; }
+    }
 };
 struct DecMemKV {
     unsigned mem, wk, wv;
@@ -365,13 +389,13 @@
         u.A = mem + (unsigned)(pm * 256 * 2048) * 2u; u.B = (kv ? wv : wk) + (unsigned)(l * 2048 * 2048 + pn * 256 * 2048) * 2u;
         u.ooff = (long)(kv ? O_PMEMV : O_PMEMK) + (long)l * 2097152 + (long)pm * 256 * 2048 + pn * 256;
         u.ooff2 = kv ? -1 : ((long)(l * 12 + pm) * 256 * 2048 + pn * 256);
-        u.r0 = pm * 256; u.c0 = pn * 256; u.nvalid = 256; u.aux = 0; }
+        u.r0 = pm * 256; u.c0 = pn * 256; u.nvalid = 256; u.aux = 0;  u.nt = 32; u.kind = 0; }
 };
 struct DecMemVT {
     unsigned wv, mem;
     DI void operator()(int L, GUnit& u) const { const int l = L >> 5, t = L & 31, pm = t & 7, pn = t >> 3;
         u.A = wv + (unsigned)(l * 2048 * 2048 + pm * 256 * 2048) * 2u; u.B = mem + (unsigned)(pn * 256 * 2048) * 2u;
-        u.ooff = ((long)(l * 12 + pn) * 2048 + pm * 256) * 256; u.ooff2 = -1; u.r0 = pm * 256; u.c0 = 0; u.nvalid = 256; u.aux = 0; }
+        u.ooff = ((long)(l * 12 + pn) * 2048 + pm * 256) * 256; u.ooff2 = -1; u.r0 = pm * 256; u.c0 = 0; u.nvalid = 256; u.aux = 0;  u.nt = 32; u.kind = 0; }
 };
 struct DecXS {
     unsigned qx, memk;
@@ -380,7 +404,7 @@
         if (L < 128) { const int panel = L & 7, bh = L >> 3; h = bh & 3; sg = bh >> 2; r0 = sg * 2048 + panel * 256; nv = 256; }
         else { const int s = L - 128; h = s & 3; const int b = s >> 2; sg = 4 + b; r0 = RP + b * 32; nv = 32; }
         u.A = qx + (unsigned)(r0 * 2048 + h * 512) * 2u; u.B = memk + (unsigned)(sg * 256 * 2048 + h * 512) * 2u;
-        u.ooff = (long)r0 * 1024 + h * 256; u.ooff2 = -1; u.r0 = r0; u.c0 = 0; u.nvalid = nv; u.aux = h; }
+        u.ooff = (long)r0 * 1024 + h * 256; u.ooff2 = -1; u.r0 = r0; u.c0 = 0; u.nvalid = nv; u.aux = h;  u.nt = 8; u.kind = 0; }
 };
 struct DecXPV {
     unsigned e, memvt;
@@ -389,7 +413,7 @@
         if (L < 256) { const int panel = L & 7, x = L >> 3; half = x & 1; h = (x >> 1) & 3; sg = x >> 3; r0 = sg * 2048 + panel * 256; nv = 256; }
         else { const int s = L - 256; half = s & 1; h = (s >> 1) & 3; const int b = s >> 3; sg = 4 + b; r0 = RP + b * 32; nv = 32; }
         u.A = e + (unsigned)(r0 * 1024 + h * 256) * 2u; u.B = memvt + (unsigned)((sg * 2048 + h * 512 + half * 256) * 256) * 2u;
-        u.ooff = (long)r0 * 2048 + h * 512 + half * 256; u.ooff2 = -1; u.r0 = r0; u.c0 = h * 512 + half * 256; u.nvalid = nv; u.aux = h; }
+        u.ooff = (long)r0 * 2048 + h * 512 + half * 256; u.ooff2 = -1; u.r0 = r0; u.c0 = h * 512 + half * 256; u.nvalid = nv; u.aux = h;  u.nt = 4; u.kind = 0; }
 };
 
 DI int first_of(int vcu, int G, int off) { int f = vcu - (off % G); return f < 0 ? f + G : f; }
@@ -400,32 +424,90 @@
 };
 DI Frame refresh(const Frame& F0) { Frame F = F0; F.lane = lane_id_asm(); F.tid = F.wave * 64 + F.lane; return F; }
 
+struct TrJob { int in_idx, soff, lds_, tN, doff, ldd, dcol0, rowmap, t0; };
+struct TrTab { int n, total; int lstart[5]; TrJob j[112]; };
+constexpr TrTab make_trtab() {
+    TrTab T{}; int n = 0, t = 0;
+    auto add = [&](int in_idx, long soff, int lds_, int K, int N, size_t doff, int ldd, int dcol0, int rowmap) {
+        T.j[n] = TrJob{in_idx, (int)soff, lds_, N / 128, (int)doff, ldd, dcol0, rowmap, t}; t += (K / 128) * (N / 128); ++n; };
+    for (int l = 0; l < 4; ++l) {
+        add(27, (long)l * 2048 * 2048, 2048, 2048, 2048, WS_WK + (size_t)l * 2048 * 2048 * 2, 2048, 0, 0);
+        add(28, (long)l * 2048 * 2048, 2048, 2048, 2048, WS_WV + (size_t)l * 2048 * 2048 * 2, 2048, 0, 0);
+        for (int b = 0; b < 8; ++b)
+            add(4, ((long)l * 8 + b) * 256 * 2048, 2048, 256, 2048, WS_MEMVT + ((size_t)l * 12 + 4 + b) * 2048 * 256 * 2, 256, 0, 0);
+    }
+    for (int j = 0; j < 2; ++j) {
+        add(10, (long)j * 2048 * INC, INC, 2048, 2816, WS_WIN + (size_t)j * INP * 2048 * 2, 2048, 0, 0);
+        add(23, (long)j * 2048 * 2048, 2048, 2048, 2048, WS_WOUT + (size_t)j * 2048 * 2048 * 2, 2048, 0, 0);
+        add(12, (long)j * 512 * 1536, 1536, 512, 1536, WS_WUQ + (size_t)j * 1536 * 512 * 2, 512, 0, 1);
+        add(14, (long)j * 256 * 1024, 1024, 256, 1024, WS_WUK + (size_t)j * 1024 * 256 * 2, 256, 0, 0);
+        add(15, (long)j * 256 * 1024, 1024, 256, 1024, WS_WUV + (size_t)j * 1024 * 256 * 2, 256, 0, 0);
+        for (int g = 0; g < 4; ++g)
+            add(24, ((long)j * 4 + g) * 512 * 512, 512, 512, 512, WS_WPOOL + ((size_t)j * 2048 * 512 + (size_t)g * 512 * 512) * 2, 512, 0, 0);
+        for (int h = 0; h < 8; ++h) {
+            add(18, ((long)j * 8 + h) * 128 * 128, 128, 128, 128, WS_WGT + ((size_t)j * 2048 * 256 + (size_t)h * 256 * 256) * 2, 256, (h & 1) * 128, 0);
+            add(20, ((long)j * 8 + h) * 128 * 128, 128, 128, 128, WS_WGT + ((size_t)j * 2048 * 256 + (size_t)h * 256 * 256 + 128 * 256) * 2, 256, (h & 1) * 128, 0);
+        }
+    }
+    for (int l = 0; l < 4; ++l) {
+        T.lstart[l] = t;
+        add(26, (long)l * 2048 * 2048, 2048, 2048, 2048, WS_WQ + (size_t)l * 2048 * 2048 * 2, 2048, 0, 0);
+        add(29, (long)l * 2048 * 2048, 2048, 2048, 2048, WS_WO + (size_t)l * 2048 * 2048 * 2, 2048, 0, 0);
+        add(30, (long)l * 2048 * 8192, 8192, 2048, 8192, WS_WUP + (size_t)l * 8192 * 2048 * 2, 2048, 0, 0);
+        add(31, (long)l * 8192 * 2048, 2048, 8192, 2048, WS_WDN + (size_t)l * 2048 * 8192 * 2, 8192, 0, 0);
+    }
+    T.lstart[4] = t;
+    T.n = n; T.total = t; return T;
+}
+__device__ const TrTab g_trtab = make_trtab();
+static_assert(make_trtab().n <= 112, "job table size");
+
 DI int uq_rowmap(int n) { const int h = n / 192, d = n - h * 192; if (d < 128) return n; const int e = d - 128; return h * 192 + 128 + 2 * (e & 31) + (e >> 5); }
-DI void tr_job(const Frame& F, int& off, const float* src, int lds_, int K, int N, bf16_t* dst, int ldd, int dcol0, int rowmap) {
+DI void tr_range(const Frame& F, const Params& p, int t_begin, int t_end, int rank, int nranks) {
     LAS float* tile = (LAS float*)(F.lds + STAGE_OFF);
-    const int tK = K / 128, tN = N / 128, nt = tK * tN;
-    for (int t = first_of(F.vcu, F.G, off); t < nt; t += F.G) {
-        const int tk = t / tN, tn = t - tk * tN;
-        const float* s = src + (size_t)(tk * 128) * lds_ + tn * 128;
-#pragma unroll
-        for (int i = 0; i < 8; ++i) { const int idx = F.tid + i * 512; const int rr = idx >> 5, c4 = (idx & 31) * 4;
-            const f32x4 v = *(const f32x4*)(s + (size_t)rr * lds_ + c4);
-            tile[rr * 129 + c4 + 0] = v[0]; tile[rr * 129 + c4 + 1] = v[1]; tile[rr * 129 + c4 + 2] = v[2]; tile[rr * 129 + c4 + 3] = v[3]; }
-        __syncthreads();
-#pragma unroll
-        for (int i = 0; i < 4; ++i) { const int idx = F.tid + i * 512; const int n = idx >> 4, k8 = (idx & 15) * 8;
-            u32x4 w;
-            w.x = pk2(tile[(k8 + 0) * 129 + n], tile[(k8 + 1) * 129 + n]); w.y = pk2(tile[(k8 + 2) * 129 + n], tile[(k8 + 3) * 129 + n]);
-            w.z = pk2(tile[(k8 + 4) * 129 + n], tile[(k8 + 5) * 129 + n]); w.w = pk2(tile[(k8 + 6) * 129 + n], tile[(k8 + 7) * 129 + n]);
-            const int ng = tn * 128 + n; const int nr = rowmap ? uq_rowmap(ng) : ng;
-            *(u32x4*)(dst + (size_t)nr * ldd + dcol0 + tk * 128 + k8) = w; }
-        __syncthreads();
-    }
-    off += nt;
+    const int njobs = g_trtab.n;
+    if (rank < 0 || t_begin + rank >= t_end) return;
+    int ji = 0;
+    f32x4 va[8], vb[8]; TrJob ja, jb; int ta = t_begin + rank, tb = ta + nranks;
+#define TR_LOAD(v_, j_, t_) do { if ((t_) < t_end) { while (ji + 1 < njobs && (t_) >= g_trtab.j[ji + 1].t0) ++ji; j_ = g_trtab.j[ji]; \
+        const int q_ = (t_) - j_.t0, tk_ = q_ / j_.tN, tn_ = q_ - tk_ * j_.tN; const float* s_ = p.in[j_.in_idx] + j_.soff + (size_t)(tk_ * 128) * j_.lds_ + tn_ * 128; \
+        _Pragma("unroll") for (int i_ = 0; i_ < 8; ++i_) { const int idx_ = F.tid + i_ * 512; v_[i_] = *(const f32x4*)(s_ + (size_t)(idx_ >> 5) * j_.lds_ + (idx_ & 31) * 4); } } } while (0)
+#define TR_PROC(v_, j_, t_, tnext_) do { \
+        const TrJob cj_ = j_; const int q_ = (t_) - cj_.t0, tk_ = q_ / cj_.tN, tn_ = q_ - tk_ * cj_.tN; \
+        _Pragma("unroll") for (int i_ = 0; i_ < 8; ++i_) { const int idx_ = F.tid + i_ * 512; *(LAS f32x4*)(tile + (idx_ >> 5) * 132 + (idx_ & 31) * 4) = v_[i_]; } \
+        TR_LOAD(v_, j_, tnext_); \
+        __syncthreads(); \
+        bf16_t* dst_ = (bf16_t*)(p.ws + (size_t)(unsigned)cj_.doff); \
+        _Pragma("unroll") for (int i_ = 0; i_ < 4; ++i_) { const int n_ = F.tid & 127, k8_ = ((F.tid >> 7) + 4 * i_) * 8; u32x4 w_; \
+            w_.x = pk2(tile[(k8_ + 0) * 132 + n_], tile[(k8_ + 1) * 132 + n_]); w_.y = pk2(tile[(k8_ + 2) * 132 + n_], tile[(k8_ + 3) * 132 + n_]); \
+            w_.z = pk2(tile[(k8_ + 4) * 132 + n_], tile[(k8_ + 5) * 132 + n_]); w_.w = pk2(tile[(k8_ + 6) * 132 + n_], tile[(k8_ + 7) * 132 + n_]); \
+            const int ng_ = tn_ * 128 + n_; const int nr_ = cj_.rowmap ? uq_rowmap(ng_) : ng_; \
+            *(u32x4*)(dst_ + (size_t)nr_ * cj_.ldd + cj_.dcol0 + tk_ * 128 + k8_) = w_; } \
+        __syncthreads(); } while (0)
+    TR_LOAD(va, ja, ta); jb = ja; TR_LOAD(vb, jb, tb);
+    for (;;) {
+        const int tc = tb + nranks;
+        TR_PROC(va, ja, ta, tc);
+        if (tb >= t_end) break;
+        const int td = tc + nranks;
+        TR_PROC(vb, jb, tb, td);
+        if (tc >= t_end) break;
+        ta = tc; tb = td;
+    }
+#undef TR_LOAD
+#undef TR_PROC
 }
 DI void cvt_job(const Frame& F, const float* src, bf16_t* dst, float* dstf, size_t n) {
-    const size_t n4 = n >> 2;
-    for (size_t i = (size_t)F.vcu * 512 + F.tid; i < n4; i += (size_t)F.G * 512) {
+    const size_t n4 = n >> 2, st = (size_t)F.G * 512;
+    size_t i = (size_t)F.vcu * 512 + F.tid;
+    for (; i + 3 * st < n4; i += 4 * st) {
+        f32x4 v[4];
+#pragma unroll
+        for (int u = 0; u < 4; ++u) v[u] = *(const f32x4*)(src + (i + u * st) * 4);
+#pragma unroll
+        for (int u = 0; u < 4; ++u) { u32x2 w; w.x = pk2(v[u][0], v[u][1]); w.y = pk2(v[u][2], v[u][3]); *(u32x2*)(dst + (i + u * st) * 4) = w; if (dstf) *(f32x4*)(dstf + (i + u * st) * 4) = v[u]; }
+    }
+    for (; i < n4; i += st) {
         const f32x4 v = *(const f32x4*)(src + i * 4);
         u32x2 w; w.x = pk2(v[0], v[1]); w.y = pk2(v[2], v[3]);
         *(u32x2*)(dst + i * 4) = w;
@@ -440,32 +522,9 @@
 DI void p0_prologue(const Frame& F0, const Params& p) {
     const Frame F = refresh(F0);
     unsigned char* ws = p.ws;
-    int off = 0;
-    for (int j = 0; j < 2; ++j) {
-        tr_job(F, off, p.in[10] + (size_t)j * 2048 * INC, INC, 2048, 2816, (bf16_t*)(ws + WS_WIN) + (size_t)j * INP * 2048, 2048, 0, 0);
-        tr_job(F, off, p.in[12] + (size_t)j * 512 * 1536, 1536, 512, 1536, (bf16_t*)(ws + WS_WUQ) + (size_t)j * 1536 * 512, 512, 0, 1);
-        tr_job(F, off, p.in[14] + (size_t)j * 256 * 1024, 1024, 256, 1024, (bf16_t*)(ws + WS_WUK) + (size_t)j * 1024 * 256, 256, 0, 0);
-        tr_job(F, off, p.in[15] + (size_t)j * 256 * 1024, 1024, 256, 1024, (bf16_t*)(ws + WS_WUV) + (size_t)j * 1024 * 256, 256, 0, 0);
-        for (int h = 0; h < 8; ++h) {
-            bf16_t* g = (bf16_t*)(ws + WS_WGT) + (size_t)j * 2048 * 256 + (size_t)h * 256 * 256;
-            tr_job(F, off, p.in[18] + ((size_t)j * 8 + h) * 128 * 128, 128, 128, 128, g, 256, (h & 1) * 128, 0);
-            tr_job(F, off, p.in[20] + ((size_t)j * 8 + h) * 128 * 128, 128, 128, 128, g + 128 * 256, 256, (h & 1) * 128, 0);
-        }
-        tr_job(F, off, p.in[23] + (size_t)j * 2048 * 2048, 2048, 2048, 2048, (bf16_t*)(ws + WS_WOUT) + (size_t)j * 2048 * 2048, 2048, 0, 0);
-        for (int g = 0; g < 4; ++g)
-            tr_job(F, off, p.in[24] + ((size_t)j * 4 + g) * 512 * 512, 512, 512, 512, (bf16_t*)(ws + WS_WPOOL) + (size_t)j * 2048 * 512 + (size_t)g * 512 * 512, 512, 0, 0);
-    }
-    for (int l = 0; l < 4; ++l) {
-        tr_job(F, off, p.in[26] + (size_t)l * 2048 * 2048, 2048, 2048, 2048, (bf16_t*)(ws + WS_WQ) + (size_t)l * 2048 * 2048, 2048, 0, 0);
-        tr_job(F, off, p.in[27] + (size_t)l * 2048 * 2048, 2048, 2048, 2048, (bf16_t*)(ws + WS_WK) + (size_t)l * 2048 * 2048, 2048, 0, 0);
-        tr_job(F, off, p.in[28] + (size_t)l * 2048 * 2048, 2048, 2048, 2048, (bf16_t*)(ws + WS_WV) + (size_t)l * 2048 * 2048, 2048, 0, 0);
-        tr_job(F, off, p.in[29] + (size_t)l * 2048 * 2048, 2048, 2048, 2048, (bf16_t*)(ws + WS_WO) + (size_t)l * 2048 * 2048, 2048, 0, 0);
-        tr_job(F, off, p.in[30] + (size_t)l * 2048 * 8192, 8192, 2048, 8192, (bf16_t*)(ws + WS_WUP) + (size_t)l * 8192 * 2048, 2048, 0, 0);
-        tr_job(F, off, p.in[31] + (size_t)l * 8192 * 2048, 2048, 8192, 2048, (bf16_t*)(ws + WS_WDN) + (size_t)l * 2048 * 8192, 8192, 0, 0);
-        for (int b = 0; b < 8; ++b)
-            tr_job(F, off, p.in[4] + ((size_t)l * 8 + b) * 256 * 2048, 2048, 256, 2048, (bf16_t*)(ws + WS_MEMVT) + ((size_t)l * 12 + 4 + b) * 2048 * 256, 256, 0, 0);
+    tr_range(F, p, 0, g_trtab.lstart[1], F.vcu, F.G);
+    for (int l = 0; l < 4; ++l)
         cvt_job(F, p.in[3] + (size_t)l * 8 * 256 * 2048, (bf16_t*)(ws + WS_MEMK) + ((size_t)l * 12 + 4) * 256 * 2048, nullptr, (size_t)8 * 256 * 2048);
-    }
     for (int j = 0; j < 2; ++j) {
         const float* src = p.in[10] + (size_t)j * 2048 * INC; bf16_t* dst = (bf16_t*)(ws + WS_WIN) + (size_t)j * INP * 2048;
         for (int i = F.vcu * 512 + F.tid; i < 64 * 2048; i += F.G * 512) { const int k = i >> 6, n = 2816 + (i & 63); dst[(size_t)n * 2048 + k] = (bf16_t)(pk2(src[(size_t)k * INC + n], 0.f) & 0xffffu); }
@@ -496,27 +555,59 @@
           const float inv = powf(10000.0f, -(float)ii / 32.0f); const float ang = (float)pos * inv; rc[i] = (float)cos((double)ang); rsn[i] = (float)sin((double)ang); } }
 }
 
-DI void ln_phase(const Frame& F0, const float* tb, const float* g, const float* b, float* xf, bf16_t* xb) {
+DI void ln_row(const f32x4 (&v)[8], int lane, const float* g, const float* b, float* xfr, bf16_t* xbr) {
+    float s = 0.f;
+#pragma unroll
+    for (int i = 0; i < 8; ++i) s += (v[i][0] + v[i][1]) + (v[i][2] + v[i][3]);
+#pragma unroll
+    for (int o = 32; o >= 1; o >>= 1) s += __shfl_xor(s, o);
+    const float mu = s * (1.0f / D); float q = 0.f;
+#pragma unroll
+    for (int i = 0; i < 8; ++i) { const f32x4 d = v[i] - mu; q += (d[0] * d[0] + d[1] * d[1]) + (d[2] * d[2] + d[3] * d[3]); }
+#pragma unroll
+    for (int o = 32; o >= 1; o >>= 1) q += __shfl_xor(q, o);
+    const float rstd = rsqrtf(q * (1.0f / D) + LN_EPS);
+#pragma unroll
+    for (int i = 0; i < 8; ++i) { const int c = (i * 64 + lane) * 4;
+        const f32x4 gg = *(const f32x4*)(g + c), bb = *(const f32x4*)(b + c);
+        const f32x4 o = (v[i] - mu) * rstd * gg + bb;
+        *(f32x4*)(xfr + c) = o;
+        u32x2 w; w.x = pk2(o[0], o[1]); w.y = pk2(o[2], o[3]); *(u32x2*)(xbr + c) = w; }
+}
+DI void ln_phase(const Frame& F0, const float* tb, const float* g, const float* b, float* xf, bf16_t* xb, const float* slab, int ns, bool do_sample) {
     const Frame F = refresh(F0);
-    for (int r = F.vcu * 8 + F.wave; r < R; r += F.G * 8) {
+    for (int r = F.vcu * 8 + F.wave; r < RP; r += F.G * 8) {
         const float* src = tb + (size_t)r * D;
-        f32x4 v[8]; float s = 0.f;
-#pragma unroll
-        for (int i = 0; i < 8; ++i) { v[i] = *(const f32x4*)(src + (i * 64 + F.lane) * 4); s += (v[i][0] + v[i][1]) + (v[i][2] + v[i][3]); }
-#pragma unroll
-        for (int o = 32; o >= 1; o >>= 1) s += __shfl_xor(s, o);
-        const float mu = s * (1.0f / D); float q = 0.f;
-#pragma unroll
-        for (int i = 0; i < 8; ++i) { const f32x4 d = v[i] - mu; q += (d[0] * d[0] + d[1] * d[1]) + (d[2] * d[2] + d[3] * d[3]); }
-#pragma unroll
-        for (int o = 32; o >= 1; o >>= 1) q += __shfl_xor(q, o);
-        const float rstd = rsqrtf(q * (1.0f / D) + LN_EPS);
-#pragma unroll
-        for (int i = 0; i < 8; ++i) { const int c = (i * 64 + F.lane) * 4;
-            const f32x4 gg = *(const f32x4*)(g + c), bb = *(const f32x4*)(b + c);
-            const f32x4 o = (v[i] - mu) * rstd * gg + bb;
-            *(f32x4*)(xf + (size_t)r * D + c) = o;
-            u32x2 w; w.x = pk2(o[0], o[1]); w.y = pk2(o[2], o[3]); *(u32x2*)(xb + (size_t)r * D + c) = w; }
+        f32x4 v[8];
+#pragma unroll
+        for (int i = 0; i < 8; ++i) v[i] = *(const f32x4*)(src + (i * 64 + F.lane) * 4);
+        ln_row(v, F.lane, g, b, xf + (size_t)r * D, xb + (size_t)r * D);
+    }
+    const float* xin = (const float*)((const unsigned char*)tb - WS_TB + WS_XF);
+    LAS float* red = (LAS float*)(F.lds + STAGE_OFF);
+    if (do_sample) for (int sr = F.vcu; sr < RS; sr += F.G) {
+        f32x4 a[8];
+#pragma unroll
+        for (int i = 0; i < 8; ++i) a[i] = (f32x4){0.f, 0.f, 0.f, 0.f};
+        for (int sl = F.wave; sl < ns; sl += 8) {
+            const float* src = slab + ((size_t)sl * 256 + sr) * D;
+#pragma unroll
+            for (int i = 0; i < 8; ++i) a[i] += *(const f32x4*)(src + (i * 64 + F.lane) * 4);
+        }
+#pragma unroll
+        for (int i = 0; i < 8; ++i) *(LAS f32x4*)(red + F.wave * 2048 + (i * 64 + F.lane) * 4) = a[i];
+        __syncthreads();
+        if (F.wave == 0) {
+            const size_t r = (size_t)RP + sr;
+            f32x4 v[8];
+#pragma unroll
+            for (int i = 0; i < 8; ++i) { const int c = (i * 64 + F.lane) * 4; f32x4 t = *(const f32x4*)(xin + r * D + c) * DN_ALPHA;
+#pragma unroll
+                for (int w = 0; w < 8; ++w) t += *(const LAS f32x4*)(red + w * 2048 + c);
+                v[i] = t; }
+            ln_row(v, F.lane, g, b, xf + r * D, xb + r * D);
+        }
+        __syncthreads();
     }
 }
 
@@ -531,6 +622,17 @@
     const float* qg = p.in[11] + (size_t)j * 512; const float* kg = p.in[13] + (size_t)j * 256;
     const float* cst = p.in[8] + (size_t)j * 8 * 3 * 1024;
     const int lane = F.lane;
+    float cwr[2][4][8], cbr[2][8];
+#pragma unroll
+    for (int g = 0; g < 2; ++g) {
+        const int c = g * 512 + lane * 8;
+#pragma unroll
+        for (int k = 0; k < 4; ++k) { const f32x4 w0 = *(const f32x4*)(cw + k * 1024 + c), w1 = *(const f32x4*)(cw + k * 1024 + c + 4);
+            cwr[g][k][0] = w0[0]; cwr[g][k][1] = w0[1]; cwr[g][k][2] = w0[2]; cwr[g][k][3] = w0[3]; cwr[g][k][4] = w1[0]; cwr[g][k][5] = w1[1]; cwr[g][k][6] = w1[2]; cwr[g][k][7] = w1[3]; }
+        const f32x4 b0 = *(const f32x4*)(cb + c), b1 = *(const f32x4*)(cb + c + 4);
+        cbr[g][0] = b0[0]; cbr[g][1] = b0[1]; cbr[g][2] = b0[2]; cbr[g][3] = b0[3]; cbr[g][4] = b1[0]; cbr[g][5] = b1[1]; cbr[g][6] = b1[2]; cbr[g][7] = b1[3];
+    }
+    const f32x4 qg0 = *(const f32x4*)(qg + lane * 8), qg1 = *(const f32x4*)(qg + lane * 8 + 4), kg0 = *(const f32x4*)(kg + lane * 4);
     for (int r = F.vcu * 8 + F.wave; r < R; r += F.G * 8) {
         const bool smp = r >= RP; const int b = smp ? ((r - RP) >> 5) : (r >> 11); const int t = smp ? ((r - RP) & 31) : (r & 2047);
         const int pos = smp ? 1024 + t : t; const int T = smp ? 32 : 2048;
@@ -552,11 +654,11 @@
             }
             float o[8];
 #pragma unroll
-            for (int e = 0; e < 8; ++e) o[e] = cb[c + e];
+            for (int e = 0; e < 8; ++e) o[e] = cbr[g][e];
 #pragma unroll
             for (int k = 0; k < 4; ++k)
 #pragma unroll
-                for (int e = 0; e < 8; ++e) o[e] += cw[k * 1024 + c + e] * uu[k][e];
+                for (int e = 0; e < 8; ++e) o[e] += cwr[g][k][e] * uu[k][e];
             u32x4 w; w.x = pk2(o[0], o[1]); w.y = pk2(o[2], o[3]); w.z = pk2(o[4], o[5]); w.w = pk2(o[6], o[7]);
             *(u32x4*)(ucb + (size_t)r * 1024 + c) = w;
             if (t >= T - 3) {
@@ -573,7 +675,7 @@
 #pragma unroll
             for (int o = 32; o >= 1; o >>= 1) ss += __shfl_xor(ss, o);
             const float rs = rsqrtf(ss * (1.0f / 512.0f) + RMS_EPS);
-            const f32x4 g0 = *(const f32x4*)(qg + lane * 8), g1 = *(const f32x4*)(qg + lane * 8 + 4);
+            const f32x4 g0 = qg0, g1 = qg1;
             u32x4 ow; ow.x = pk2(x[0] * rs * g0[0], x[1] * rs * g0[1]); ow.y = pk2(x[2] * rs * g0[2], x[3] * rs * g0[3]);
             ow.z = pk2(x[4] * rs * g1[0], x[5] * rs * g1[1]); ow.w = pk2(x[6] * rs * g1[2], x[7] * rs * g1[3]);
             *(u32x4*)(cqn + (size_t)r * 512 + lane * 8) = ow;
@@ -586,7 +688,7 @@
 #pragma unroll
             for (int o = 32; o >= 1; o >>= 1) ss += __shfl_xor(ss, o);
             const float rs = rsqrtf(ss * (1.0f / 256.0f) + RMS_EPS);
-            const f32x4 g0 = *(const f32x4*)(kg + lane * 4);
+            const f32x4 g0 = kg0;
             const f32x4 o = (f32x4){x[0] * rs * g0[0], x[1] * rs * g0[1], x[2] * rs * g0[2], x[3] * rs * g0[3]};
             float* dst = smp ? (p.out + O_SCKV + (((size_t)j * 8 + b) * 32 + t) * 256 + lane * 4) : (p.out + O_PCKV + (((size_t)j * 4 + b) * 2048 + t) * 256 + lane * 4);
             *(f32x4*)dst = o;
@@ -604,6 +706,8 @@
 }
 
 DI float gelu_tanh(float x) { const float y = 0.7978845608028654f * (x + 0.044715f * x * x * x); const float e = __expf(2.0f * y); const float th = 1.0f - 2.0f / (e + 1.0f); return 0.5f * x * (1.0f + th); }
+DI float one_minus_exp(float x) {
+    return (x > -0.02f) ? -x * (1.0f + x * (0.5f + x * (0.16666667f + x * 0.041666668f))) : 1.0f - __expf(x); }
 DI void scan_phase(const Frame& F0, const Params& p, int j) {
     const Frame F = refresh(F0);
     unsigned char* ws = p.ws;
@@ -619,10 +723,10 @@
             const bf16_t* pr = gat + row0 * 2048 + (ch >> 7) * 256 + (ch & 127);
             const bf16_t* pu = ucb + row0 * 1024 + ch;
             float h = 0.f, Aacc = 1.f;
-#pragma unroll 8
+#pragma unroll 16
             for (int s = 0; s < 64; ++s) {
                 const float rr = bf2f(pr[(size_t)s * 2048]), ig = bf2f(pr[(size_t)s * 2048 + 128]), u = bf2f(pu[(size_t)s * 1024]);
-                const float la = clam * rr, a = __expf(la), mult = sqrtf(-expm1f(2.0f * la));
+                const float la = clam * rr, a = __expf(la), mult = sqrtf(one_minus_exp(2.0f * la));
                 h = a * h + mult * (ig * u); Aacc *= a;
             }
             sA[seg * 16 + (F.tid & 15)] = Aacc; sB[seg * 16 + (F.tid & 15)] = h;
@@ -632,10 +736,10 @@
             h = hin;
             const bf16_t* pg = zb + row0 * INP + 1024 + ch;
             bf16_t* po = mix + row0 * 2048 + ch;
-#pragma unroll 8
+#pragma unroll 16
             for (int s = 0; s < 64; ++s) {
                 const float rr = bf2f(pr[(size_t)s * 2048]), ig = bf2f(pr[(size_t)s * 2048 + 128]), u = bf2f(pu[(size_t)s * 1024]), gt = bf2f(pg[(size_t)s * INP]);
-                const float la = clam * rr, a = __expf(la), mult = sqrtf(-expm1f(2.0f * la));
+                const float la = clam * rr, a = __expf(la), mult = sqrtf(one_minus_exp(2.0f * la));
                 h = a * h + mult * (ig * u);
                 po[(size_t)s * 2048] = (bf16_t)(pk2(h * gelu_tanh(gt), 0.f) & 0xffffu);
             }
@@ -653,7 +757,7 @@
 #pragma unroll 8
             for (int s = 0; s < 32; ++s) {
                 const float rr = bf2f(pr[(size_t)s * 2048]), ig = bf2f(pr[(size_t)s * 2048 + 128]), u = bf2f(pu[(size_t)s * 1024]), gt = bf2f(pg[(size_t)s * INP]);
-                const float la = clam * rr, a = __expf(la), mult = sqrtf(-expm1f(2.0f * la));
+                const float la = clam * rr, a = __expf(la), mult = sqrtf(one_minus_exp(2.0f * la));
                 h = a * h + mult * (ig * u);
                 po[(size_t)s * 2048] = (bf16_t)(pk2(h * gelu_tanh(gt), 0.f) & 0xffffu);
             }
@@ -776,31 +880,46 @@
     }
 }
 
+template <int W> DI void pool_seg(const float* xf, const float* pst, bf16_t* pd, float* out, int j, int r0, int c) {
+    const bool smp = r0 >= RP; const int b = smp ? ((r0 - RP) >> 5) : (r0 >> 11); const int t0 = smp ? ((r0 - RP) & 31) : (r0 & 2047);
+    const int T = smp ? 32 : 2048;
+    f32x4 a[16 + W - 1];
+#pragma unroll
+    for (int i = 0; i < 16; ++i) a[W - 1 + i] = *(const f32x4*)(xf + (size_t)(r0 + i) * D + c);
+#pragma unroll
+    for (int k = 1; k < W; ++k) { const int tt = t0 - k;
+        if (tt >= 0) a[W - 1 - k] = *(const f32x4*)(xf + (size_t)(r0 - k) * D + c);
+        else if (smp) a[W - 1 - k] = *(const f32x4*)(pst + ((size_t)b * 15 + (15 + tt)) * 2048 + c);
+        else a[W - 1 - k] = (f32x4){0.f, 0.f, 0.f, 0.f}; }
+    f32x4 s = (f32x4){0.f, 0.f, 0.f, 0.f};
+#pragma unroll
+    for (int k = 1; k < W; ++k) s += a[W - 1 - k];
+#pragma unroll
+    for (int i = 0; i < 16; ++i) {
+        const int t = t0 + i; const f32x4 x = a[W - 1 + i];
+        s += x;
+        const int pos = smp ? 1024 + t : t; const int cnt = (pos + 1) < W ? (pos + 1) : W;
+        const f32x4 dd = s * (1.0f / (float)cnt) - x;
+        u32x2 w; w.x = pk2(dd[0], dd[1]); w.y = pk2(dd[2], dd[3]); *(u32x2*)(pd + (size_t)(r0 + i) * D + c) = w;
+        s -= a[i];
+        if (t >= T - 15) {
+            float* dst = smp ? (out + O_SPOOL + (((size_t)j * 8 + b) * 15 + (t - (T - 15))) * 2048 + c) : (out + O_PPOOL + (((size_t)j * 4 + b) * 15 + (t - (T - 15))) * 2048 + c);
+            *(f32x4*)dst = x;
+        }
+    }
+}
 DI void pool_phase(const Frame& F0, const Params& p, int j) {
     const Frame F = refresh(F0);
     unsigned char* ws = p.ws;
     const float* xf = (const float*)(ws + WS_XF); bf16_t* pd = (bf16_t*)(ws + WS_MIX);
     const float* pst = p.in[9] + (size_t)j * 8 * 15 * 2048;
-    const int c = F.tid * 4, grp = c >> 9, wlen = 2 << grp;
-    for (int sgm = F.vcu; sgm < 264; sgm += F.G) {
-        const int r0 = sgm * 32; const bool smp = r0 >= RP; const int b = smp ? ((r0 - RP) >> 5) : (r0 >> 11); const int t0 = smp ? 0 : (r0 & 2047);
-        const int T = smp ? 32 : 2048;
-#define POOL_FULL(tt_) (((tt_) >= 0) ? *(const f32x4*)(xf + (size_t)(r0 - t0 + (tt_)) * D + c) : (smp ? *(const f32x4*)(pst + ((size_t)b * 15 + (15 + (tt_))) * 2048 + c) : (f32x4){0.f, 0.f, 0.f, 0.f}))
-        f32x4 s = (f32x4){0.f, 0.f, 0.f, 0.f};
-        for (int k = 1; k < wlen; ++k) { const int tt0 = t0 - k; s += POOL_FULL(tt0); }
-        for (int i = 0; i < 32; ++i) {
-            const int t = t0 + i; const size_t r = (size_t)r0 + i;
-            const f32x4 x = *(const f32x4*)(xf + r * D + c);
-            s += x;
-            const int pos = smp ? 1024 + t : t; const int cnt = (pos + 1) < wlen ? (pos + 1) : wlen;
-            const f32x4 dd = s * (1.0f / (float)cnt) - x;
-            u32x2 w; w.x = pk2(dd[0], dd[1]); w.y = pk2(dd[2], dd[3]); *(u32x2*)(pd + r * D + c) = w;
-            { const int tt1 = t - wlen + 1; s -= POOL_FULL(tt1); }
-            if (t >= T - 15) {
-                float* dst = smp ? (p.out + O_SPOOL + (((size_t)j * 8 + b) * 15 + (t - (T - 15))) * 2048 + c) : (p.out + O_PPOOL + (((size_t)j * 4 + b) * 15 + (t - (T - 15))) * 2048 + c);
-                *(f32x4*)dst = x;
-            }
-        }
+    const int c = F.tid * 4, g2 = F.wave >> 1;
+    for (int task = F.vcu; task < 528; task += F.G) {
+        const int r0 = task * 16;
+        if (g2 == 0) pool_seg<2>(xf, pst, pd, p.out, j, r0, c);
+        else if (g2 == 1) pool_seg<4>(xf, pst, pd, p.out, j, r0, c);
+        else if (g2 == 2) pool_seg<8>(xf, pst, pd, p.out, j, r0, c);
+        else pool_seg<16>(xf, pst, pd, p.out, j, r0, c);
     }
 }
 
@@ -815,109 +934,119 @@
     __syncthreads();
     unsigned char* ws = p.ws;
     XcdBarrier bar; bar.bar = (unsigned*)(ws + WS_CTL); bar.x = 0; bar.st = MISC;
-    const bool multi = (p.ph_hi - p.ph_lo) > 1;
+    const bool multi = (MK_LAUNCHES == 1) || (p.ph_hi - p.ph_lo) > 1;
     if (multi) bar = xcd_barrier_post((unsigned*)(ws + WS_CTL), MISC);
     bool did = false;
+#if MK_LAUNCHES == 1
+    constexpr int lo = 0, hi = NPH;
+#else
     const int lo = p.ph_lo, hi = p.ph_hi;
-#define PHASE(id) if (lo <= (id) && (id) < hi && ((did ? (xcd_barrier(bar), 0) : 0), did = true, __builtin_amdgcn_s_waitcnt(0), true))
+#endif
+#define PHASE(id) if (lo <= (id) && (id) < hi && ((did ? (xcd_barrier(bar), (((PROBE_DUP) >> 14) & 1) ? xcd_barrier(bar) : (void)0, 0) : 0), did = true, __builtin_amdgcn_s_waitcnt(0), true))
     LAS unsigned char* stage = F.lds + STAGE_OFF;
     const int G = F.G, vcu = F.vcu;
 
-    bf16_t* xb = (bf16_t*)(ws + WS_XB); float* xf = (float*)(ws + WS_XF); float* tb = (float*)(ws + WS_TB);
-
-    PHASE(0) { p0_prologue(F, p); }
-
-    PHASE(1) {
+    bf16_t* xb = (bf16_t*)(ws + WS_XB); float* xf = (float*)(ws + WS_XF); float* tb = (float*)(ws + WS_TB); float* slab = (float*)(ws + WS_SLAB);
+
+    PHASE(0) DUP(0) { p0_prologue(F, p); }
+
+    PHASE(1) DUP(1) {
         const bf16_t* membf = (const bf16_t*)(ws + WS_MEMBF);
         { DecMemKV dc{(unsigned)WS_MEMBF, (unsigned)WS_WK, (unsigned)WS_WV};
-          EpiF32<F_MEMKV> ep{p.out, 2048, nullptr, nullptr, (bf16_t*)(ws + WS_MEMK), 2048};
-          gemm_phase(F.wave, (const char*)ws, stage, 2048, 2048, 2048, first_of(vcu, G, 0), G, 256, dc, ep); }
+          EpiF32<F_MEMKV> ep{p.out, 2048, nullptr, nullptr, (bf16_t*)(ws + WS_MEMK), 2048, nullptr};
+          gemm_phase(F.wave, (const char*)ws, stage, 2048, 2048, first_of(vcu, G, 0), G, 256, dc, ep); }
         { DecMemVT dc{(unsigned)WS_WV, (unsigned)WS_MEMBF};
-          EpiBF<BF_PLAIN> ep{(bf16_t*)(ws + WS_MEMVT), 256, nullptr, nullptr, nullptr, nullptr, 0.f};
-          gemm_phase(F.wave, (const char*)ws, stage, 2048, 2048, 2048, first_of(vcu, G, 256), G, 128, dc, ep); }
+          EpiBF<BF_PLAIN> ep{(bf16_t*)(ws + WS_MEMVT), 256, nullptr, nullptr, nullptr, nullptr, 0.f, nullptr};
+          gemm_phase(F.wave, (const char*)ws, stage, 2048, 2048, first_of(vcu, G, 256), G, 128, dc, ep); }
     }
 
     for (int l = 0; l < 4; ++l) {
         const int j = l >> 1, base = 2 + 14 * l;
         const float* lng = p.in[32] + (size_t)l * 3 * D; const float* lnb = p.in[33] + (size_t)l * 3 * D;
         if ((l & 1) == 0) {
-            PHASE(base + 0) {
-                DecDense dc{(unsigned)WS_XB, (unsigned)(WS_WIN + (size_t)(j * INP * 2048) * 2), 2048, 2048, INP, 33, 12, 1 << 20, 0};
-                EpiBF<BF_PLAIN> ep{(bf16_t*)(ws + WS_ZB), INP, nullptr, nullptr, nullptr, nullptr, 0.f};
-                gemm_phase(F.wave, (const char*)ws, stage, 2048, 2048, 2048, first_of(vcu, G, 0), G, 33 * 12, dc, ep);
-            }
-            PHASE(base + 1) { e2_phase(F, p, j); }
-            PHASE(base + 2) {
+            PHASE(base + 0) DUP(2) {
+                DecDense dc{(unsigned)WS_XB, (unsigned)(WS_WIN + (size_t)(j * INP * 2048) * 2), 2048, 2048, INP, 33, 12, 1 << 20, 0, 2048, 0, 0};
+                EpiBF<BF_PLAIN> ep{(bf16_t*)(ws + WS_ZB), INP, nullptr, nullptr, nullptr, nullptr, 0.f, nullptr};
+                gemm_phase(F.wave, (const char*)ws, stage, 2048, 2048, first_of(vcu, G, 0), G, 33 * 12, dc, ep);
+            }
+            PHASE(base + 1) DUP(3) { e2_phase(F, p, j); }
+            PHASE(base + 2) DUP(4) {
                 int off = 0;
                 {
-                    DecDense dc{(unsigned)WS_UCB, (unsigned)(WS_WGT + (size_t)(j * 2048 * 256) * 2), 1024, 256, 2048, 33, 8, 2, 256};
-                    EpiBF<BF_SIGMOID> ep{(bf16_t*)(ws + WS_GAT), 2048, (const float*)(ws + WS_CTL + 32768) + (size_t)j * 2048, nullptr, nullptr, nullptr, 0.f};
-                    gemm_phase(F.wave, (const char*)ws, stage, 256, 1024, 256, first_of(vcu, G, off), G, 33 * 8, dc, ep); off += 33 * 8;
+                    DecDense dc{(unsigned)WS_UCB, (unsigned)(WS_WGT + (size_t)(j * 2048 * 256) * 2), 1024, 256, 2048, 33, 8, 2, 256, 256, 0, 0};
+                    EpiBF<BF_SIGMOID> ep{(bf16_t*)(ws + WS_GAT), 2048, (const float*)(ws + WS_CTL + 32768) + (size_t)j * 2048, nullptr, nullptr, nullptr, 0.f, nullptr};
+                    gemm_phase(F.wave, (const char*)ws, stage, 1024, 256, first_of(vcu, G, off), G, 33 * 8, dc, ep); off += 33 * 8;
                 }
                 {
-                    DecDense dc{(unsigned)WS_CQN, (unsigned)(WS_WUQ + (size_t)(j * 1536 * 512) * 2), 512, 512, 1536, 33, 6, 1 << 20, 0};
-                    EpiBF<BF_ROPE> ep{(bf16_t*)(ws + WS_Q), 1536, nullptr, (const float*)(ws + WS_ROPE), (const float*)(ws + WS_ROPE) + 2048 * 32, nullptr, 0.f};
-                    gemm_phase(F.wave, (const char*)ws, stage, 512, 512, 512, first_of(vcu, G, off), G, 33 * 6, dc, ep); off += 33 * 6;
+                    DecDense dc{(unsigned)WS_CQN, (unsigned)(WS_WUQ + (size_t)(j * 1536 * 512) * 2), 512, 512, 1536, 33, 6, 1 << 20, 0, 512, 0, 0};
+                    EpiBF<BF_ROPE> ep{(bf16_t*)(ws + WS_Q), 1536, nullptr, (const float*)(ws + WS_ROPE), (const float*)(ws + WS_ROPE) + 2048 * 32, nullptr, 0.f, nullptr};
+                    gemm_phase(F.wave, (const char*)ws, stage, 512, 512, first_of(vcu, G, off), G, 33 * 6, dc, ep); off += 33 * 6;
                 }
                 {
-                    DecDense dc{(unsigned)(WS_CKV + (size_t)(j * KEYSPAD * 256) * 2), (unsigned)(WS_WUK + (size_t)(j * 1024 * 256) * 2), 256, 256, 1024, 65, 4, 1 << 20, 0};
-                    EpiBF<BF_PLAIN> ep{(bf16_t*)(ws + WS_KN), 1024, nullptr, nullptr, nullptr, nullptr, 0.f};
-                    gemm_phase(F.wave, (const char*)ws, stage, 256, 256, 256, first_of(vcu, G, off), G, 65 * 4, dc, ep); off += 65 * 4;
+                    DecDense dc{(unsigned)(WS_CKV + (size_t)(j * KEYSPAD * 256) * 2), (unsigned)(WS_WUK + (size_t)(j * 1024 * 256) * 2), 256, 256, 1024, 65, 4, 1 << 20, 0, 256, 0, 0};
+                    EpiBF<BF_PLAIN> ep{(bf16_t*)(ws + WS_KN), 1024, nullptr, nullptr, nullptr, nullptr, 0.f, nullptr};
+                    gemm_phase(F.wave, (const char*)ws, stage, 256, 256, first_of(vcu, G, off), G, 65 * 4, dc, ep); off += 65 * 4;
                 }
                 {
-                    DecDense dc{(unsigned)(WS_WUV + (size_t)(j * 1024 * 256) * 2), (unsigned)(WS_CKV + (size_t)(j * KEYSPAD * 256) * 2), 256, 256, KEYS, 4, 65, 1 << 20, 0};
-                    EpiBF<BF_PLAIN> ep{(bf16_t*)(ws + WS_VT), KEYS, nullptr, nullptr, nullptr, nullptr, 0.f};
-                    gemm_phase(F.wave, (const char*)ws, stage, 256, 256, 256, first_of(vcu, G, off), G, 4 * 65, dc, ep); off += 4 * 65;
+                    DecDense dc{(unsigned)(WS_WUV + (size_t)(j * 1024 * 256) * 2), (unsigned)(WS_CKV + (size_t)(j * KEYSPAD * 256) * 2), 256, 256, KEYS, 4, 65, 1 << 20, 0, 256, 0, 0};
+                    EpiBF<BF_PLAIN> ep{(bf16_t*)(ws + WS_VT), KEYS, nullptr, nullptr, nullptr, nullptr, 0.f, nullptr};
+                    gemm_phase(F.wave, (const char*)ws, stage, 256, 256, first_of(vcu, G, off), G, 4 * 65, dc, ep); off += 4 * 65;
                 }
             }
-            PHASE(base + 3) { scan_phase(F, p, j); __syncthreads(); attn_phase(F, p, j); }
-            PHASE(base + 4) {
-                DecDense dc{(unsigned)WS_MIX, (unsigned)(WS_WOUT + (size_t)(j * 2048 * 2048) * 2), 2048, 2048, 2048, 33, 8, 1 << 20, 0};
-                EpiF32<F_RESID> ep{tb, 2048, xf, nullptr, nullptr, 0};
-                gemm_phase(F.wave, (const char*)ws, stage, 2048, 2048, 2048, first_of(vcu, G, 0), G, 33 * 8, dc, ep);
-            }
-            PHASE(base + 5) { ln_phase(F, tb, lng, lnb, xf, xb); }
+            PHASE(base + 3) { DUP(5) { scan_phase(F, p, j); __syncthreads(); } DUP(6) { attn_phase(F, p, j); } }
+            PHASE(base + 4) DUP(7) {
+                DecDense dc{(unsigned)WS_MIX, (unsigned)(WS_WOUT + (size_t)(j * 2048 * 2048) * 2), 2048, 2048, 2048, 32, 8, 1 << 20, 0, 2048, 16, 128};
+                EpiF32<F_RESID> ep{tb, 2048, xf, nullptr, nullptr, 0, slab};
+                gemm_phase(F.wave, (const char*)ws, stage, 2048, 2048, first_of(vcu, G, 0), G, 32 * 8 + 8 * 16, dc, ep);
+            }
+            PHASE(base + 5) DUP(8) { ln_phase(F, tb, lng, lnb, xf, xb, slab, 16, rep_ == 0); }
         } else {
-            PHASE(base + 0) { pool_phase(F, p, j); }
-            PHASE(base + 1) {
-                DecDense dc{(unsigned)WS_MIX, (unsigned)(WS_WPOOL + (size_t)(j * 2048 * 512) * 2), 2048, 512, 2048, 33, 8, 2, 512};
-                EpiF32<F_RESID> ep{tb, 2048, xf, p.in[25] + (size_t)j * 2048, nullptr, 0};
-                gemm_phase(F.wave, (const char*)ws, stage, 512, 2048, 512, first_of(vcu, G, 0), G, 33 * 8, dc, ep);
-            }
-            PHASE(base + 2) { ln_phase(F, tb, lng, lnb, xf, xb); }
-        }
-        PHASE(base + 6) {
-            DecDense dc{(unsigned)WS_XB, (unsigned)(WS_WQ + (size_t)(l * 2048 * 2048) * 2), 2048, 2048, 2048, 33, 8, 1 << 20, 0};
-            EpiBF<BF_PLAIN> ep{(bf16_t*)(ws + WS_QX), 2048, nullptr, nullptr, nullptr, nullptr, 0.f};
-            gemm_phase(F.wave, (const char*)ws, stage, 2048, 2048, 2048, first_of(vcu, G, 0), G, 33 * 8, dc, ep);
-        }
-        PHASE(base + 7) {
+            PHASE(base + 0) DUP(9) { pool_phase(F, p, j); }
+            PHASE(base + 1) DUP(9) {
+                DecDense dc{(unsigned)WS_MIX, (unsigned)(WS_WPOOL + (size_t)(j * 2048 * 512) * 2), 2048, 512, 2048, 32, 8, 2, 512, 512, 4, 128};
+                EpiF32<F_RESID> ep{tb, 2048, xf, p.in[25] + (size_t)j * 2048, nullptr, 0, slab};
+                gemm_phase(F.wave, (const char*)ws, stage, 2048, 512, first_of(vcu, G, 0), G, 32 * 8 + 8 * 4, dc, ep);
+            }
+            PHASE(base + 2) DUP(8) { ln_phase(F, tb, lng, lnb, xf, xb, slab, 4, rep_ == 0); }
+        }
+        PHASE(base + 6) DUP(10) {
+            DecDense dc{(unsigned)WS_XB, (unsigned)(WS_WQ + (size_t)(l * 2048 * 2048) * 2), 2048, 2048, 2048, 33, 8, 1 << 20, 0, 2048, 0, 0};
+            EpiBF<BF_PLAIN> ep{(bf16_t*)(ws + WS_QX), 2048, nullptr, nullptr, nullptr, nullptr, 0.f, nullptr};
+            gemm_phase(F.wave, (const char*)ws, stage, 2048, 2048, first_of(vcu, G, 0), G, 33 * 8, dc, ep);
+            if (l < 3) { const int rem = 33 * 8 - G;
+                const bool tail = rem > 0 && rem < G; const Frame Ff = refresh(F);
+                tr_range(Ff, p, g_trtab.lstart[l + 1], g_trtab.lstart[l + 1] + 1240, tail ? vcu - rem : vcu, tail ? G - rem : G); }
+        }
+        PHASE(base + 7) DUP(11) {
             DecXS dc{(unsigned)WS_QX, (unsigned)(WS_MEMK + (size_t)(l * 12 * 256 * 2048) * 2)};
-            EpiBF<BF_EXP> ep{(bf16_t*)(ws + WS_E), 1024, nullptr, nullptr, nullptr, (float*)(ws + WS_RS4), 0.044194173824159216f};
-            gemm_phase(F.wave, (const char*)ws, stage, 512, 2048, 2048, first_of(vcu, G, 0), G, 160, dc, ep);
-        }
-        PHASE(base + 8) {
+            EpiBF<BF_EXP> ep{(bf16_t*)(ws + WS_E), 1024, nullptr, nullptr, nullptr, (float*)(ws + WS_RS4), 0.044194173824159216f, nullptr};
+            gemm_phase(F.wave, (const char*)ws, stage, 2048, 2048, first_of(vcu, G, 0), G, 160, dc, ep);
+        }
+        PHASE(base + 8) DUP(11) {
             DecXPV dc{(unsigned)WS_E, (unsigned)(WS_MEMVT + (size_t)(l * 12 * 2048 * 256) * 2)};
-            EpiBF<BF_DIV> ep{(bf16_t*)(ws + WS_OX), 2048, nullptr, nullptr, nullptr, (float*)(ws + WS_RS4), 0.f};
-            gemm_phase(F.wave, (const char*)ws, stage, 256, 1024, 256, first_of(vcu, G, 0), G, 320, dc, ep);
-        }
-        PHASE(base + 9) {
-            DecDense dc{(unsigned)WS_OX, (unsigned)(WS_WO + (size_t)(l * 2048 * 2048) * 2), 2048, 2048, 2048, 33, 8, 1 << 20, 0};
-            EpiF32<F_RESID> ep{tb, 2048, xf, nullptr, nullptr, 0};
-            gemm_phase(F.wave, (const char*)ws, stage, 2048, 2048, 2048, first_of(vcu, G, 0), G, 33 * 8, dc, ep);
-        }
-        PHASE(base + 10) { ln_phase(F, tb, lng + D, lnb + D, xf, xb); }
-        PHASE(base + 11) {
-            DecDense dc{(unsigned)WS_XB, (unsigned)(WS_WUP + (size_t)(l * 8192 * 2048) * 2), 2048, 2048, DFF, 33, 32, 1 << 20, 0};
-            EpiBF<BF_RELU2> ep{(bf16_t*)(ws + WS_HB), DFF, nullptr, nullptr, nullptr, nullptr, 0.f};
-            gemm_phase(F.wave, (const char*)ws, stage, 2048, 2048, 2048, first_of(vcu, G, 0), G, 33 * 32, dc, ep);
-        }
-        PHASE(base + 12) {
-            DecDense dc{(unsigned)WS_HB, (unsigned)(WS_WDN + (size_t)(l * 2048 * 8192) * 2), DFF, DFF, 2048, 33, 8, 1 << 20, 0};
-            EpiF32<F_RESID> ep{tb, 2048, xf, nullptr, nullptr, 0};
-            gemm_phase(F.wave, (const char*)ws, stage, DFF, DFF, DFF, first_of(vcu, G, 0), G, 33 * 8, dc, ep);
-        }
-        PHASE(base + 13) { ln_phase(F, tb, lng + 2 * D, lnb + 2 * D, (l == 3) ? (p.out + O_Y) : xf, xb); }
+            EpiBF<BF_DIV> ep{(bf16_t*)(ws + WS_OX), 2048, nullptr, nullptr, nullptr, (float*)(ws + WS_RS4), 0.f, nullptr};
+            gemm_phase(F.wave, (const char*)ws, stage, 1024, 256, first_of(vcu, G, 0), G, 320, dc, ep);
+        }
+        PHASE(base + 9) DUP(7) {
+            DecDense dc{(unsigned)WS_OX, (unsigned)(WS_WO + (size_t)(l * 2048 * 2048) * 2), 2048, 2048, 2048, 32, 8, 1 << 20, 0, 2048, 16, 128};
+            EpiF32<F_RESID> ep{tb, 2048, xf, nullptr, nullptr, 0, slab};
+            gemm_phase(F.wave, (const char*)ws, stage, 2048, 2048, first_of(vcu, G, 0), G, 32 * 8 + 8 * 16, dc, ep);
+        }
+        PHASE(base + 10) DUP(8) { ln_phase(F, tb, lng + D, lnb + D, xf, xb, slab, 16, rep_ == 0); }
+        PHASE(base + 11) DUP(12) {
+            DecDense dc{(unsigned)WS_XB, (unsigned)(WS_WUP + (size_t)(l * 8192 * 2048) * 2), 2048, 2048, DFF, 33, 32, 1 << 20, 0, 2048, 0, 0};
+            EpiBF<BF_RELU2> ep{(bf16_t*)(ws + WS_HB), DFF, nullptr, nullptr, nullptr, nullptr, 0.f, nullptr};
+            gemm_phase(F.wave, (const char*)ws, stage, 2048, 2048, first_of(vcu, G, 0), G, 33 * 32, dc, ep);
+            if (l < 3) { const int rem = (33 * 32) % G;
+                const bool tail = rem > 0; const Frame Ff = refresh(F);
+                tr_range(Ff, p, g_trtab.lstart[l + 1] + 1240, g_trtab.lstart[l + 2], tail ? vcu - rem : vcu, tail ? G - rem : G); }
+        }
+        PHASE(base + 12) DUP(13) {
+            DecDense dc{(unsigned)WS_HB, (unsigned)(WS_WDN + (size_t)(l * 2048 * 8192) * 2), DFF, DFF, 2048, 32, 8, 1 << 20, 0, DFF, 32, 256};
+            EpiF32<F_RESID> ep{tb, 2048, xf, nullptr, nullptr, 0, slab};
+            gemm_phase(F.wave, (const char*)ws, stage, DFF, DFF, first_of(vcu, G, 0), G, 32 * 8 + 8 * 32, dc, ep);
+        }
+        PHASE(base + 13) DUP(8) { ln_phase(F, tb, lng + 2 * D, lnb + 2 * D, (l == 3) ? (p.out + O_Y) : xf, xb, slab, 32, rep_ == 0); }
     }
 #undef PHASE
 }
```

Result: faster. 5.241 ms (-10.5%).
